# Optimization experiments

Hardware: AMD Instinct MI355X
Metric: run time of the kernel (lower is better)

Reference implementation:

```python
import math
import jax
import jax.numpy as jnp
from jax import lax
import numpy as np


D_MODEL = 1024
BATCH = 8
SEQ = 4096
DEPTH = 1

GRID_W = 64
CTX_LEN = 256
RET_HEADS = 4
RET_DK = D_MODEL // RET_HEADS
RET_DV = 2 * RET_DK
RET_CHUNK = 128
DIFF_DH = 64
DIFF_HEADS = D_MODEL // (2 * DIFF_DH)
DIFF_BLOCK = 128
D_FF = ((8 * D_MODEL // 3 + 127) // 128) * 128
CONV_W = 3
ROPE_BASE = 10000.0
LN_EPS = 1e-5
RET_Q = RET_HEADS * RET_DK
RET_V = RET_HEADS * RET_DV
DIFF_QK = DIFF_HEADS * 2 * DIFF_DH
DIFF_V = DIFF_HEADS * 2 * DIFF_DH
IN_SIZES = (RET_Q, RET_Q, RET_V, RET_V, DIFF_QK, DIFF_QK, DIFF_V, D_MODEL, D_MODEL)
N_IN = 2 * RET_Q + 2 * RET_V + 2 * DIFF_QK + DIFF_V + 2 * D_MODEL


def layer_norm(x, g, b):
    xf = x.astype(jnp.float32)
    mu = xf.mean(-1, keepdims=True)
    var = jnp.mean(jnp.square(xf - mu), -1, keepdims=True)
    return ((xf - mu) * lax.rsqrt(var + LN_EPS) * g + b).astype(x.dtype)


def axial_rope(row, col, head_dim):
    half = head_dim // 2
    inv = ROPE_BASE ** (-(jnp.arange(0, half, 2, dtype=jnp.float32) / half))
    ang = jnp.concatenate([row[:, None] * inv, col[:, None] * inv], axis=-1)
    return jnp.cos(ang), jnp.sin(ang)


def apply_rope(x, cos, sin):
    d = x.shape[-1] // 2
    x1, x2 = x[..., :d], x[..., d:]
    return jnp.concatenate([x1 * cos - x2 * sin, x2 * cos + x1 * sin], axis=-1)


def split_in(p):
    offs = np.cumsum(IN_SIZES)[:-1].tolist()
    return jnp.split(p, offs, axis=-1)


def to_heads(t, n):
    B, T, _ = t.shape
    return t.reshape(B, T, n, -1).transpose(0, 2, 1, 3)


def merge_heads(t):
    B, H, T, d = t.shape
    return t.transpose(0, 2, 1, 3).reshape(B, T, H * d)


def diff_qk_heads(t):
    B, T, _ = t.shape
    return t.reshape(B, T, DIFF_HEADS, 2, DIFF_DH).transpose(0, 2, 3, 1, 4)


def project_heads(p, rope_ret=None, rope_dif=None):
    qr, kr, vr, gr, qd, kd, vd, gate_r, gate_d = split_in(p)
    qr, kr, vr = to_heads(qr, RET_HEADS), to_heads(kr, RET_HEADS), to_heads(vr, RET_HEADS)
    qd, kd = diff_qk_heads(qd), diff_qk_heads(kd)
    vd = to_heads(vd, DIFF_HEADS)
    if rope_ret is not None:
        qr, kr = apply_rope(qr, *rope_ret), apply_rope(kr, *rope_ret)
        qd, kd = apply_rope(qd, *rope_dif), apply_rope(kd, *rope_dif)
    return (qr, kr * RET_DK ** -0.5, vr, gr, qd * DIFF_DH ** -0.5, kd, vd, gate_r, gate_d)


def retention_chunked(q, k, v, log_g, s0):
    B, H, T, _ = q.shape
    dv = v.shape[-1]
    n = T // RET_CHUNK
    pos = jnp.arange(RET_CHUNK, dtype=jnp.float32)
    rel = pos[:, None] - pos[None, :]
    d_in = jnp.where(rel >= 0, jnp.exp(jnp.maximum(rel, 0.0) * log_g[:, None, None]), 0.0)
    d_q = jnp.exp((pos + 1.0) * log_g[:, None])[..., None]
    d_k = jnp.exp((RET_CHUNK - 1.0 - pos) * log_g[:, None])[..., None]
    d_s = jnp.exp(RET_CHUNK * log_g)[:, None, None]

    def chunks(t):
        return t.reshape(B, H, n, RET_CHUNK, t.shape[-1]).transpose(2, 0, 1, 3, 4)

    def step(s, qkv):
        qc, kc, vc = qkv
        inner = jnp.einsum('bhqd,bhkd->bhqk', qc, kc) * d_in
        y = jnp.einsum('bhqk,bhkv->bhqv', inner, vc) + jnp.einsum('bhqd,bhdv->bhqv', qc, s) * d_q
        s = s * d_s + jnp.einsum('bhkd,bhkv->bhdv', kc * d_k, vc)
        return s, y

    s_fin, ys = lax.scan(step, s0, (chunks(q), chunks(k), chunks(v)))
    return ys.transpose(1, 2, 0, 3, 4).reshape(B, H, T, dv), s_fin


def context_state(k, v, log_g, reverse):
    P = k.shape[2]
    pos = jnp.arange(P, dtype=jnp.float32)
    dist = pos if reverse else (P - 1.0) - pos
    w = jnp.exp(dist[None, :] * log_g[:, None])
    return jnp.einsum('bhtd,bhtv->bhdv', k * w[None, :, :, None], v)


def flip_t(t):
    return t[:, :, ::-1]


def diff_attention(q, k, v, lam):
    B, H, _, T, d = q.shape
    nb = T // DIFF_BLOCK
    qb = q.reshape(B, H, 2, nb, DIFF_BLOCK, d).transpose(3, 0, 1, 2, 4, 5)

    def one(qblk):
        s = jnp.einsum('bhcqd,bhckd->bhcqk', qblk, k)
        p = jax.nn.softmax(s, axis=-1)
        a = p[:, :, 0] - lam * p[:, :, 1]
        return jnp.einsum('bhqk,bhkv->bhqv', a, v)

    o = lax.map(one, qb)
    return o.transpose(1, 2, 0, 3, 4).reshape(B, H, T, v.shape[-1])


def retention_readout(y, g, w):
    mu = y.mean(-1, keepdims=True)
    var = jnp.mean(jnp.square(y - mu), -1, keepdims=True)
    y = merge_heads((y - mu) * lax.rsqrt(var + LN_EPS))
    return (jax.nn.silu(g) * y) @ w


def diff_readout(o, g_sub, lam_init, w):
    o = o * lax.rsqrt(jnp.mean(jnp.square(o), -1, keepdims=True) + LN_EPS) * g_sub * (1.0 - lam_init)
    return merge_heads(o) @ w


def merge_branches(y_ret, y_dif, gate_r, gate_d, b_gate, w_o):
    gr = jax.nn.sigmoid(gate_r + b_gate[:D_MODEL])
    gd = jax.nn.sigmoid(gate_d + b_gate[D_MODEL:])
    return (gr * y_ret + gd * y_dif) @ w_o


def dwconv_centred(a, w, b):
    pad = CONV_W // 2
    T = a.shape[1]
    ap = jnp.pad(a, ((0, 0), (pad, pad), (0, 0)))
    out = b
    for j in range(CONV_W):
        out = out + ap[:, j:j + T] * w[j]
    return out


def conv_ffn(h, w_up, conv_w, conv_b, w_down):
    u, gate = jnp.split(h @ w_up, 2, axis=-1)
    u = dwconv_centred(u, conv_w, conv_b)
    return (jax.nn.gelu(u, approximate=False) * gate) @ w_down


def setup_inputs(seed: int = 0) -> dict:
    key = jax.random.key(seed)
    ks = jax.random.split(key, 24)
    L, D = DEPTH, D_MODEL
    beta = (8.0 * DEPTH) ** -0.25

    def nrm(k, shape, scale):
        return scale * jax.random.normal(k, shape, jnp.float32)

    gamma0 = 1.0 - 2.0 ** (-5.0 - np.arange(RET_HEADS, dtype=np.float32))
    logit0 = jnp.asarray(np.log(gamma0 / (1.0 - gamma0)), jnp.float32)
    return {
        'x': nrm(ks[0], (BATCH, SEQ, D), 1.0),
        'c': nrm(ks[1], (BATCH, D), 1.0),
        'ctx': nrm(ks[2], (BATCH, CTX_LEN, D), 1.0),
        'c_ctx': nrm(ks[3], (D,), 1.0),
        'ln_in_g': 1.0 + nrm(ks[4], (D,), 0.02),
        'ln_in_b': nrm(ks[5], (D,), 0.02),
        'w_mod': nrm(ks[6], (L, D, 6 * D), 0.5 * D ** -0.5),
        'b_mod': nrm(ks[7], (L, 6 * D), 0.02),
        'w_in': nrm(ks[8], (L, D, N_IN), D ** -0.5),
        'b_gate': nrm(ks[9], (L, 2 * D), 0.02),
        'ret_decay_logit': logit0 + nrm(ks[10], (L, 2, RET_HEADS), 0.1),
        'diff_lambda': nrm(ks[11], (L, 4, DIFF_DH), 0.1),
        'diff_subln_g': 1.0 + nrm(ks[12], (L, 2 * DIFF_DH), 0.02),
        'w_ret_out': nrm(ks[13], (L, RET_V, D), RET_V ** -0.5),
        'w_diff_out': nrm(ks[14], (L, DIFF_V, D), DIFF_V ** -0.5),
        'w_o': nrm(ks[15], (L, D, D), beta * D ** -0.5),
        'ln1_g': 1.0 + nrm(ks[16], (L, D), 0.02),
        'ln1_b': nrm(ks[17], (L, D), 0.02),
        'w_up': nrm(ks[18], (L, D, 2 * D_FF), D ** -0.5),
        'conv_w': nrm(ks[19], (L, CONV_W, D_FF), CONV_W ** -0.5),
        'conv_b': nrm(ks[20], (L, D_FF), 0.02),
        'w_down': nrm(ks[21], (L, D_FF, D), beta * D_FF ** -0.5),
        'ln2_g': 1.0 + nrm(ks[22], (L, D), 0.02),
        'ln2_b': nrm(ks[23], (L, D), 0.02),
    }


def reference(x, c, ctx, c_ctx, ln_in_g, ln_in_b, w_mod, b_mod, w_in, b_gate, ret_decay_logit,
              diff_lambda, diff_subln_g, w_ret_out, w_diff_out, w_o, ln1_g, ln1_b,
              w_up, conv_w, conv_b, w_down, ln2_g, ln2_b):
    f32 = jnp.float32
    dtype = x.dtype
    S = x.shape[1]
    ROWS = S // GRID_W
    row = jnp.repeat(jnp.arange(ROWS, dtype=f32), GRID_W)
    col = jnp.tile(jnp.arange(GRID_W, dtype=f32), ROWS)
    rope_ret = axial_rope(row, col, RET_DK)
    rope_dif = axial_rope(row, col, DIFF_DH)
    alpha = (2.0 * DEPTH) ** 0.25

    x = layer_norm(x, ln_in_g, ln_in_b)
    xc = layer_norm(ctx, ln_in_g, ln_in_b)
    cond = jax.nn.silu(c)
    cond_ctx = jax.nn.silu(c_ctx)

    for i in range(DEPTH):
        ctx_out = i < DEPTH - 1
        lam_init = 0.8 - 0.6 * math.exp(-0.3 * i)
        mod = cond @ w_mod[i] + b_mod[i]
        mod_c = cond_ctx @ w_mod[i] + b_mod[i]
        sh1, sc1, g1, sh2, sc2, g2 = jnp.split(mod[:, None, :], 6, axis=-1)
        sh1c, sc1c, g1c, sh2c, sc2c, g2c = jnp.split(mod_c, 6)

        lq1, lk1, lq2, lk2 = diff_lambda[i].astype(f32)
        lam = jnp.exp(jnp.sum(lq1 * lk1)) - jnp.exp(jnp.sum(lq2 * lk2)) + lam_init
        log_g = jax.nn.log_sigmoid(ret_decay_logit[i].astype(f32))

        p = ((x * (1 + sc1) + sh1) @ w_in[i]).astype(f32)
        pc = ((xc * (1 + sc1c) + sh1c) @ w_in[i]).astype(f32)
        qr, kr, vr, gr, qd, kd, vd, gate_r, gate_d = project_heads(p, rope_ret, rope_dif)
        qr_c, kr_c, vr_c, gr_c, qd_c, kd_c, vd_c, gate_r_c, gate_d_c = project_heads(pc)

        if ctx_out:
            zeros = jnp.zeros(kr_c.shape[:2] + (RET_DK, RET_DV), f32)
            yc_f, s_f = retention_chunked(qr_c, kr_c, vr_c, log_g[0], zeros)
            yc_b, s_b = retention_chunked(flip_t(qr_c), flip_t(kr_c), flip_t(vr_c), log_g[1], zeros)
            yc_ret = yc_f + flip_t(yc_b)
        else:
            s_f = context_state(kr_c, vr_c, log_g[0], reverse=False)
            s_b = context_state(kr_c, vr_c, log_g[1], reverse=True)
        y_f, _ = retention_chunked(qr, kr, vr, log_g[0], s_f)
        y_b, _ = retention_chunked(flip_t(qr), flip_t(kr), flip_t(vr), log_g[1], s_b)
        y_ret = retention_readout(y_f + flip_t(y_b), gr, w_ret_out[i])

        k_all = jnp.concatenate([kd, kd_c], axis=3)
        v_all = jnp.concatenate([vd, vd_c], axis=2)
        y_dif = diff_readout(diff_attention(qd, k_all, v_all, lam), diff_subln_g[i], lam_init, w_diff_out[i])

        y_mix = merge_branches(y_ret, y_dif, gate_r, gate_d, b_gate[i], w_o[i]).astype(dtype)
        x = layer_norm(alpha * x + g1 * y_mix, ln1_g[i], ln1_b[i])

        if ctx_out:
            yc_r = retention_readout(yc_ret, gr_c, w_ret_out[i])
            yc_d = diff_readout(diff_attention(qd_c, kd_c, vd_c, lam), diff_subln_g[i], lam_init, w_diff_out[i])
            yc_mix = merge_branches(yc_r, yc_d, gate_r_c, gate_d_c, b_gate[i], w_o[i]).astype(dtype)
            xc = layer_norm(alpha * xc + g1c * yc_mix, ln1_g[i], ln1_b[i])

        y_ff = conv_ffn(x * (1 + sc2) + sh2, w_up[i], conv_w[i], conv_b[i], w_down[i])
        x = layer_norm(alpha * x + g2 * y_ff, ln2_g[i], ln2_b[i])
        if ctx_out:
            yc_ff = conv_ffn(xc * (1 + sc2c) + sh2c, w_up[i], conv_w[i], conv_b[i], w_down[i])
            xc = layer_norm(alpha * xc + g2c * yc_ff, ln2_g[i], ln2_b[i])

    return x
```

## Files before the change

### kernel.hip

```cpp
#include <hip/hip_runtime.h>
#include <hip/hip_cooperative_groups.h>
namespace cg = cooperative_groups;
#include <cstdio>
#include <cstdint>
#include <cmath>

typedef unsigned short bf16_t;
typedef short bf16x8 __attribute__((ext_vector_type(8)));
typedef float f32x4 __attribute__((ext_vector_type(4)));

constexpr int D = 1024, NB = 8, SEQ = 4096, CTX = 256, ML = NB * SEQ  , MC = NB * CTX  , MA = ML + MC  ;
constexpr int NIN = 11264, DFF = 2816;
constexpr int C_QR = 0, C_KR = 1024, C_VR = 2048, C_GR = 4096, C_QD = 6144, C_KD = 7168, C_VD = 8192, C_GATE = 9216;
constexpr float LN_EPS = 1e-5f;
constexpr float ALPHA = 1.189207115002721f;
constexpr float LAM_INIT = 0.2f;

constexpr size_t MiB = 1u << 20;
constexpr size_t WS_MOD = 0;
constexpr size_t WS_TAB = 256 * 1024;
constexpr size_t WS_SCAL = 320 * 1024;
constexpr size_t WS_BAR = 384 * 1024;
constexpr size_t WS_STATS = 512 * 1024;
constexpr size_t WS_RS = 1 * MiB;
constexpr size_t WS_WIN = 2 * MiB;
constexpr size_t WS_WRET = 24 * MiB;
constexpr size_t WS_WDIF = 28 * MiB;
constexpr size_t WS_WO = 30 * MiB;
constexpr size_t WS_WUP = 32 * MiB;
constexpr size_t WS_WDN = 43 * MiB;
constexpr size_t WS_XM = 50 * MiB;
constexpr size_t WS_R = 118 * MiB;
constexpr size_t WS_QR = WS_R;
constexpr size_t WS_KR = WS_R + 64 * MiB;
constexpr size_t WS_VR = WS_R + 132 * MiB;
constexpr size_t WS_SST = WS_R + 272 * MiB;
constexpr size_t WS_QD = WS_R;
constexpr size_t WS_KD = WS_R + 64 * MiB;
constexpr size_t WS_VD = WS_R + 132 * MiB;
constexpr size_t WS_OD = WS_R + 200 * MiB;
constexpr size_t WS_AD = WS_R + 328 * MiB;
constexpr size_t WS_SG = WS_R;
constexpr size_t WS_MR = WS_R + 128 * MiB;
constexpr size_t WS_MB = WS_R + 256 * MiB;
constexpr size_t WS_UG = WS_R;
constexpr size_t WS_H = WS_R + 176 * MiB;
constexpr size_t WS_NEED = 512 * MiB;

__device__ __forceinline__ float bf2f(bf16_t v) { return __uint_as_float(((unsigned)v) << 16); }
__device__ __forceinline__ bf16_t f2bf(float f) { unsigned u = __float_as_uint(f); return (bf16_t)((u + 0x7fffu + ((u >> 16) & 1u)) >> 16); }
__device__ __forceinline__ float siluf(float x) { return x / (1.f + __expf(-x)); }
__device__ __forceinline__ float sigmf(float x) { return 1.f / (1.f + __expf(-x)); }
__device__ __forceinline__ float wave_sum(float v) {
#pragma unroll
    for (int o = 1; o < 64; o <<= 1) v += __shfl_xor(v, o);
    return v;
}

#define LAS __attribute__((address_space(3)))
__device__ __forceinline__ unsigned pk2(float lo, float hi) { return (unsigned)f2bf(lo) | ((unsigned)f2bf(hi) << 16); }
typedef unsigned v4u __attribute__((ext_vector_type(4)));
template <int MAP>
__device__ __forceinline__ void transpose_item(const float* __restrict__ W, int K, int N, bf16_t* __restrict__ WT, float* scr, int item, int lane) {
    const int nblk = N / 32, kb = item / nblk, nb = item % nblk, k0 = 64 * kb, n0 = 32 * nb;
    int s0 = n0;
    if (MAP == 1) { if (n0 >= C_QD && n0 < C_QD + 2048) { const int r = n0 - C_QD, t = r >> 8, p = r & 255, bj = p >> 7, qq = p & 127; s0 = C_QD + t * 256 + 64 * (qq >> 5) + 32 * bj; } }
    if (MAP == 2) { const int t = n0 >> 8, p = n0 & 255; s0 = p < 128 ? 128 * t + p : 2816 + 128 * t + (p - 128); }
#pragma unroll 8
    for (int i = 0; i < 32; ++i) { const int kk = 2 * i + (lane >> 5); scr[kk * 33 + (lane & 31)] = W[(size_t)(k0 + kk) * N + s0 + (lane & 31)]; }
    __builtin_amdgcn_s_waitcnt(0xC07F); __builtin_amdgcn_wave_barrier();
    const int c = lane & 7;
#pragma unroll
    for (int j = 0; j < 4; ++j) { const int n = (lane >> 3) + 8 * j; const float* s = scr + (8 * c) * 33 + n;
        v4u o; o.x = pk2(s[0 * 33], s[1 * 33]); o.y = pk2(s[2 * 33], s[3 * 33]); o.z = pk2(s[4 * 33], s[5 * 33]); o.w = pk2(s[6 * 33], s[7 * 33]);
        *(v4u*)(WT + (size_t)(n0 + n) * K + k0 + 8 * c) = o; }
    __builtin_amdgcn_s_waitcnt(0xC07F); __builtin_amdgcn_wave_barrier();
}


struct Ctx { int tid, lane, wave, bx, G, gw, NGW, gt, NGT; unsigned char* lds; };

__device__ __forceinline__ void d_mod(const Ctx& C, const float* __restrict__ c, const float* __restrict__ cctx, const float* __restrict__ wmod,
                                      const float* __restrict__ bmod, float* __restrict__ MOD) {
    if (C.bx >= 192) return;
    float* sc = (float*)C.lds;
    float* red = sc + 9 * 1024;
    for (int i = C.tid; i < 9 * 1024; i += 512) { const int r = i >> 10, k = i & 1023; const float v = r < 8 ? c[r * 1024 + k] : cctx[k]; sc[i] = siluf(v); }
    __syncthreads();
    for (int grp = C.bx; grp < 192; grp += C.G) {
        const int col = C.tid & 31, ks = C.tid >> 5, j = grp * 32 + col;
        float acc[9];
#pragma unroll
        for (int r = 0; r < 9; ++r) acc[r] = 0.f;
        for (int k = ks * 64; k < ks * 64 + 64; ++k) { const float w = wmod[(size_t)k * 6144 + j];
#pragma unroll
            for (int r = 0; r < 9; ++r) acc[r] += sc[r * 1024 + k] * w; }
#pragma unroll
        for (int r = 0; r < 9; ++r) red[(ks * 9 + r) * 32 + col] = acc[r];
        __syncthreads();
        if (C.tid < 288) { const int r = C.tid >> 5, cc = C.tid & 31; float a = bmod[grp * 32 + cc];
#pragma unroll
            for (int s = 0; s < 16; ++s) a += red[(s * 9 + r) * 32 + cc];
            MOD[r * 6144 + grp * 32 + cc] = a; }
        __syncthreads();
    }
}

__device__ __forceinline__ void sincos_acc(float ang, float& cs, float& sn) {
    const double TWO_PI = 6.283185307179586476925286766559;
    double a = (double)ang; const double k = rint(a / TWO_PI); double r = a - k * TWO_PI;
    const double r2 = r * r;
    double s = 1.0, c = 1.0;
#pragma unroll
    for (int n = 13; n >= 1; --n) { s = 1.0 - s * r2 / (double)((2 * n) * (2 * n + 1)); c = 1.0 - c * r2 / (double)((2 * n - 1) * (2 * n)); }
    sn = (float)(r * s); cs = (float)c;
}
__device__ __forceinline__ void d_tables(const Ctx& C, const float* __restrict__ logit, const float* __restrict__ dlam, float* __restrict__ TAB, float* __restrict__ SCAL) {
    if (C.bx == C.G - 1) {
        if (C.tid < 64) { float a = dlam[C.tid] * dlam[64 + C.tid], b = dlam[128 + C.tid] * dlam[192 + C.tid];
            a = wave_sum(a); b = wave_sum(b);
            if (C.tid == 0) SCAL[0] = expf(a) - expf(b) + LAM_INIT;
        } else if (C.tid < 72) { const float x = logit[C.tid - 64]; SCAL[1 + C.tid - 64] = fminf(x, 0.f) - log1pf(expf(-fabsf(x))); }
    }
    for (int i = C.gt; i < 64 * 64 + 64 * 16; i += C.NGT) {
        if (i < 4096) { const int p = i >> 6, f = i & 63; const float inv = powf(10000.f, -((float)(2 * f) / 128.f)); float cs, sn; sincos_acc((float)p * inv, cs, sn); TAB[i] = cs; TAB[4096 + i] = sn; }
        else { const int q = i - 4096, p = q >> 4, f = q & 15; const float inv = powf(10000.f, -((float)(2 * f) / 32.f)); float cs, sn; sincos_acc((float)p * inv, cs, sn); TAB[8192 + q] = cs; TAB[8192 + 1024 + q] = sn; }
    }
}

__device__ __forceinline__ void d_lnmod(const Ctx& C, const float* __restrict__ x, const float* __restrict__ ctx, const float* __restrict__ g, const float* __restrict__ bb,
                                        const float* __restrict__ MOD, bf16_t* __restrict__ XM, float* __restrict__ STATS) {
    const int lane = C.lane;
    for (int row = C.gw; row < MA; row += C.NGW) {
        const float* src = row < ML ? x + (size_t)row * D : ctx + (size_t)(row - ML) * D;
        const int mr = row < ML ? row / SEQ : 8;
        const float* sh = MOD + mr * 6144; const float* sc = sh + 1024;
        f32x4 v[4]; float s = 0.f;
#pragma unroll
        for (int j = 0; j < 4; ++j) { v[j] = *(const f32x4*)(src + j * 256 + lane * 4); s += (v[j].x + v[j].y) + (v[j].z + v[j].w); }
        const float mean = wave_sum(s) * (1.f / D); float s2 = 0.f;
#pragma unroll
        for (int j = 0; j < 4; ++j) { v[j] = v[j] - mean; s2 += (v[j].x * v[j].x + v[j].y * v[j].y) + (v[j].z * v[j].z + v[j].w * v[j].w); }
        const float rstd = 1.f / sqrtf(wave_sum(s2) * (1.f / D) + LN_EPS);
        if (row < ML && lane == 0) { STATS[row * 2] = mean; STATS[row * 2 + 1] = rstd; }
#pragma unroll
        for (int j = 0; j < 4; ++j) { const int c0 = j * 256 + lane * 4;
            const f32x4 gg = *(const f32x4*)(g + c0), bv = *(const f32x4*)(bb + c0), s1 = *(const f32x4*)(sc + c0), h1 = *(const f32x4*)(sh + c0);
            const f32x4 xn = v[j] * rstd * gg + bv; const f32x4 o = xn * (s1 + 1.f) + h1;
            ushort4 w; w.x = f2bf(o.x); w.y = f2bf(o.y); w.z = f2bf(o.z); w.w = f2bf(o.w);
            *(ushort4*)(XM + (size_t)row * D + c0) = w; }
    }
}

template <class Epi>
__device__ __forceinline__ void d_gemm(const Ctx& C, const bf16_t* __restrict__ A, int lda, const bf16_t* __restrict__ Bt, int ldb, int M, int N, int K, const Epi& epi) {
    const int fr = C.lane & 15, fq = C.lane >> 4, ntn = N / 256, nt = (M / 128) * ntn;
    for (int t = C.bx; t < nt; t += C.G) {
        const int row0 = (t / ntn) * 128 + (C.wave >> 2) * 64, col0 = (t % ntn) * 256 + (C.wave & 3) * 64;
        f32x4 acc[4][4];
#pragma unroll
        for (int i = 0; i < 4; ++i)
#pragma unroll
            for (int j = 0; j < 4; ++j) acc[i][j] = (f32x4){0.f, 0.f, 0.f, 0.f};
        const bf16_t* Ap = A + (size_t)(row0 + fr) * lda + fq * 8;
        const bf16_t* Bp = Bt + (size_t)(col0 + fr) * ldb + fq * 8;
        for (int k0 = 0; k0 < K; k0 += 32) {
            bf16x8 a[4], b[4];
#pragma unroll
            for (int i = 0; i < 4; ++i) { a[i] = *(const bf16x8*)(Ap + (size_t)i * 16 * lda + k0); b[i] = *(const bf16x8*)(Bp + (size_t)i * 16 * ldb + k0); }
#pragma unroll
            for (int i = 0; i < 4; ++i)
#pragma unroll
                for (int j = 0; j < 4; ++j) acc[i][j] = __builtin_amdgcn_mfma_f32_16x16x32_bf16(a[i], b[j], acc[i][j], 0, 0, 0);
        }
#pragma unroll
        for (int i = 0; i < 4; ++i)
#pragma unroll
            for (int j = 0; j < 4; ++j)
#pragma unroll
                for (int r = 0; r < 4; ++r) epi(row0 + i * 16 + fq * 4 + r, col0 + j * 16 + fr, acc[i][j][r]);
    }
}

struct EpiRetQKV { bf16_t *QR, *KR, *VR;
    __device__ __forceinline__ void operator()(int r, int c, float v) const {
        if (c < 1024) { if (r < ML) QR[(size_t)r * 1024 + c] = f2bf(v); }
        else if (c < 2048) KR[(size_t)r * 1024 + (c - 1024)] = f2bf(v * 0.0625f);
        else VR[(size_t)r * 2048 + (c - 2048)] = f2bf(v); } };
struct EpiDifQKV { bf16_t *QD, *KD, *VD;
    __device__ __forceinline__ void operator()(int r, int c, float v) const {
        if (c < 1024) { if (r < ML) QD[(size_t)r * 1024 + c] = f2bf(v * 0.125f); }
        else if (c < 2048) KD[(size_t)r * 1024 + (c - 1024)] = f2bf(v);
        else VD[(size_t)r * 1024 + (c - 2048)] = f2bf(v); } };
struct EpiGr { bf16_t* YR; const float* RS;
    __device__ __forceinline__ void operator()(int r, int c, float v) const {
        const int h = c >> 9; const float mu = RS[(r * 4 + h) * 2], rs = RS[(r * 4 + h) * 2 + 1];
        const size_t o = (size_t)r * 2048 + c; const float yn = (bf2f(YR[o]) - mu) * rs; YR[o] = f2bf(siluf(v) * yn); } };
struct EpiGate { bf16_t* SG; const float* bg;
    __device__ __forceinline__ void operator()(int r, int c, float v) const { SG[(size_t)r * 2048 + c] = f2bf(sigmf(v + bg[c])); } };
struct EpiMr { float* MR; const bf16_t* SG;
    __device__ __forceinline__ void operator()(int r, int c, float v) const { MR[(size_t)r * 1024 + c] = bf2f(SG[(size_t)r * 2048 + c]) * v; } };
struct EpiMb { bf16_t* MB; const float* MR; const bf16_t* SG;
    __device__ __forceinline__ void operator()(int r, int c, float v) const { MB[(size_t)r * 1024 + c] = f2bf(MR[(size_t)r * 1024 + c] + bf2f(SG[(size_t)r * 2048 + 1024 + c]) * v); } };
struct EpiZ1 { float* Z; const float* x; const float* STATS; const float* g; const float* b; const float* MOD;
    __device__ __forceinline__ void operator()(int r, int c, float v) const {
        const float xn = (x[(size_t)r * 1024 + c] - STATS[r * 2]) * STATS[r * 2 + 1] * g[c] + b[c];
        Z[(size_t)r * 1024 + c] = ALPHA * xn + MOD[(r / SEQ) * 6144 + 2048 + c] * v; } };
struct EpiUG { bf16_t* UG;
    __device__ __forceinline__ void operator()(int r, int c, float v) const { UG[(size_t)r * 5632 + c] = f2bf(v); } };
struct EpiZ2 { float* Z; const float* MOD;
    __device__ __forceinline__ void operator()(int r, int c, float v) const { const size_t o = (size_t)r * 1024 + c; Z[o] = ALPHA * Z[o] + MOD[(r / SEQ) * 6144 + 5120 + c] * v; } };

__device__ __forceinline__ void d_rope_ret(const Ctx& C, bf16_t* __restrict__ X, const float* __restrict__ TAB) {
    for (int idx = C.gt; idx < ML * 512; idx += C.NGT) {
        const int row = idx >> 9, p = idx & 511, h = p >> 7, j = p & 127;
        const int t = row & (SEQ - 1), pr = t >> 6, pc = t & 63;
        const int ti = j < 64 ? pr * 64 + j : pc * 64 + (j - 64);
        const float cs = TAB[ti], sn = TAB[4096 + ti];
        bf16_t* a = X + (size_t)row * 1024 + h * 256 + j;
        const float x1 = bf2f(a[0]), x2 = bf2f(a[128]);
        a[0] = f2bf(x1 * cs - x2 * sn); a[128] = f2bf(x2 * cs + x1 * sn);
    }
}
__device__ __forceinline__ void d_rope_dif(const Ctx& C, bf16_t* __restrict__ X, const float* __restrict__ TAB) {
    for (int idx = C.gt; idx < ML * 512; idx += C.NGT) {
        const int row = idx >> 9, p = idx & 511, blk = p >> 5, j = p & 31;
        const int t = row & (SEQ - 1), pr = t >> 6, pc = t & 63;
        const int ti = j < 16 ? pr * 16 + j : pc * 16 + (j - 16);
        const float cs = TAB[8192 + ti], sn = TAB[8192 + 1024 + ti];
        bf16_t* a = X + (size_t)row * 1024 + blk * 64 + j;
        const float x1 = bf2f(a[0]), x2 = bf2f(a[32]);
        a[0] = f2bf(x1 * cs - x2 * sn); a[32] = f2bf(x2 * cs + x1 * sn);
    }
}

__device__ __forceinline__ void d_ret_naive(const Ctx& C, const bf16_t* __restrict__ QR, const bf16_t* __restrict__ KR, const bf16_t* __restrict__ VR,
                                            bf16_t* __restrict__ YR, float* __restrict__ Sg, const float* __restrict__ SCAL) {
    bf16_t* qs = (bf16_t*)C.lds; bf16_t* ks = qs + 128 * 256; bf16_t* vs = ks + 128 * 256; bf16_t* Ps = qs;
    const int tid = C.tid;
    for (int bid = C.bx; bid < 256; bid += C.G) {
    const int vsl = bid & 7, h = (bid >> 3) & 3, b = bid >> 5;
    float* S = Sg + (size_t)bid * 16384;
    const float lgf = SCAL[1 + h], lgb = SCAL[5 + h];
    const int c = tid & 63, g8 = tid >> 6;
    for (int pass = 0; pass < 2; ++pass) {
        const float lg = pass ? lgb : lgf;
        for (int i = 0; i < 32; ++i) S[(g8 * 32 + i) * 64 + c] = 0.f;
        __syncthreads();
        for (int step = 0; step < 34; ++step) {
            const bool lat = step >= 2;
            int tz = 0; asm volatile("" : "+v"(tz));
            int rowbase;
            if (!lat) { const int cc = pass ? 1 - step : step; rowbase = ML + b * CTX + cc * 128; }
            else { const int n = pass ? 33 - step : step - 2; rowbase = b * SEQ + n * 128; }
            for (int p = tid; p < 128 * 32; p += 512) { const int r = p >> 5, ch = p & 31;
                *(bf16x8*)(ks + r * 256 + ch * 8) = *(const bf16x8*)(KR + (size_t)(rowbase + r) * 1024 + h * 256 + ch * 8);
                if (lat) *(bf16x8*)(qs + r * 256 + ch * 8) = *(const bf16x8*)(QR + (size_t)(rowbase + r) * 1024 + h * 256 + ch * 8); }
            for (int p = tid; p < 128 * 8; p += 512) { const int r = p >> 3, ch = p & 7;
                *(bf16x8*)(vs + r * 64 + ch * 8) = *(const bf16x8*)(VR + (size_t)(rowbase + r) * 2048 + h * 512 + vsl * 64 + ch * 8); }
            __syncthreads();
            if (lat) {
                float yacc[16];
#pragma unroll
                for (int ii = 0; ii < 16; ++ii) { const int i = g8 * 16 + ii + tz; float a = 0.f;
#pragma unroll 2
                    for (int d = 0; d < 256; ++d) a += bf2f(qs[i * 256 + d]) * bf2f(f2bf(S[d * 64 + c]));
                    yacc[ii] = a * __expf(lg * (pass ? (float)(128 - i) : (float)(i + 1))); }
                if (pass == 0) {
                    const int j = (tid & 127) + tz, g4 = tid >> 7; float pv[32];
#pragma unroll
                    for (int ii = 0; ii < 32; ++ii) { const int i = g4 * 32 + ii; float a = 0.f;
#pragma unroll 2
                        for (int d = 0; d < 256; ++d) a += bf2f(qs[i * 256 + d]) * bf2f(ks[j * 256 + d]);
                        const float m = i > j ? __expf(lgf * (float)(i - j)) : (i < j ? __expf(lgb * (float)(j - i)) : 2.f);
                        pv[ii] = a * m; }
                    __syncthreads();
#pragma unroll
                    for (int ii = 0; ii < 32; ++ii) Ps[(g4 * 32 + ii) * 128 + j] = f2bf(pv[ii]);
                    __syncthreads();
#pragma unroll
                    for (int ii = 0; ii < 16; ++ii) { const int i = g8 * 16 + ii; float a = 0.f;
#pragma unroll 2
                        for (int jj = 0; jj < 128; ++jj) a += bf2f(Ps[i * 128 + jj]) * bf2f(vs[jj * 64 + c]);
                        yacc[ii] += a; }
                }
#pragma unroll
                for (int ii = 0; ii < 16; ++ii) { const int i = g8 * 16 + ii; bf16_t* yp = YR + (size_t)(rowbase + i) * 2048 + h * 512 + vsl * 64 + c;
                    if (pass == 0) *yp = f2bf(yacc[ii]); else *yp = f2bf(bf2f(*yp) + yacc[ii]); }
            }
            const float ds = __expf(lg * 128.f);
            float acc[32];
#pragma unroll
            for (int i = 0; i < 32; ++i) acc[i] = 0.f;
#pragma unroll 1
            for (int jj = 0; jj < 128; ++jj) { const float vv = bf2f(f2bf(bf2f(vs[jj * 64 + c]) * __expf(lg * (pass ? (float)(jj + tz) : (float)(127 - jj + tz)))));
#pragma unroll
                for (int i = 0; i < 32; ++i) acc[i] += bf2f(ks[jj * 256 + g8 * 32 + i]) * vv; }
            __syncthreads();
#pragma unroll
            for (int i = 0; i < 32; ++i) { float* sp = S + (g8 * 32 + i) * 64 + c; *sp = *sp * ds + acc[i]; }
            __syncthreads();
        }
    }
    }
}

constexpr int ATTN_NAIVE_LDS = 64 * 64 * 2 + 64 * 128 * 2 + 64 * 65 * 4;
__device__ __forceinline__ void d_attn_naive(const Ctx& C, const bf16_t* __restrict__ QD, const bf16_t* __restrict__ KD, const bf16_t* __restrict__ VD, bf16_t* __restrict__ OD) {
    const int half = C.tid >> 8, tid = C.tid & 255, qi = tid >> 2, part = tid & 3;
    unsigned char* base = C.lds + half * ATTN_NAIVE_LDS;
    bf16_t* Ks = (bf16_t*)base; bf16_t* Vs = Ks + 64 * 64; float* Pm = (float*)(Vs + 64 * 128);
    for (int vb2 = C.bx; vb2 < 4096; vb2 += C.G) {
        const int vb = vb2 * 2 + half;
        const int qb = vb & 63, cc = (vb >> 6) & 1, h = (vb >> 7) & 7, b = vb >> 10;
        const int qrow = b * SEQ + qb * 64 + qi;
        float q[64];
#pragma unroll
        for (int d = 0; d < 64; ++d) q[d] = bf2f(QD[(size_t)qrow * 1024 + h * 128 + cc * 64 + d]);
        float o[32];
#pragma unroll
        for (int e = 0; e < 32; ++e) o[e] = 0.f;
        float m = -1e30f, l = 0.f;
        for (int kt = 0; kt < 68; ++kt) {
            const int krow0 = kt < 64 ? b * SEQ + kt * 64 : ML + b * CTX + (kt - 64) * 64;
            for (int p = tid; p < 64 * 8; p += 256) { const int r = p >> 3, ch = p & 7; *(bf16x8*)(Ks + r * 64 + ch * 8) = *(const bf16x8*)(KD + (size_t)(krow0 + r) * 1024 + h * 128 + cc * 64 + ch * 8); }
            for (int p = tid; p < 64 * 16; p += 256) { const int r = p >> 4, ch = p & 15; *(bf16x8*)(Vs + r * 128 + ch * 8) = *(const bf16x8*)(VD + (size_t)(krow0 + r) * 1024 + h * 128 + ch * 8); }
            __syncthreads();
            float s[16]; float mx = -1e30f;
#pragma unroll
            for (int jj = 0; jj < 16; ++jj) { const int j = part * 16 + jj; float a = 0.f;
#pragma unroll
                for (int d = 0; d < 64; ++d) a += q[d] * bf2f(Ks[j * 64 + d]);
                s[jj] = a; mx = fmaxf(mx, a); }
            mx = fmaxf(mx, __shfl_xor(mx, 1)); mx = fmaxf(mx, __shfl_xor(mx, 2));
            const float mn = fmaxf(m, mx), al = __expf(m - mn); m = mn;
            float ps = 0.f;
#pragma unroll
            for (int jj = 0; jj < 16; ++jj) { const float p = __expf(s[jj] - mn); ps += p; Pm[qi * 65 + part * 16 + jj] = bf2f(f2bf(p)); }
            l = l * al + ps;
#pragma unroll
            for (int e = 0; e < 32; ++e) o[e] *= al;
            __syncthreads();
            for (int j = 0; j < 64; ++j) { const float p = Pm[qi * 65 + j];
#pragma unroll
                for (int e = 0; e < 32; ++e) o[e] += p * bf2f(Vs[j * 128 + part * 32 + e]); }
            __syncthreads();
        }
        l += __shfl_xor(l, 1); l += __shfl_xor(l, 2);
        const float il = 1.f / l;
#pragma unroll
        for (int e = 0; e < 32; ++e) OD[(size_t)qrow * 2048 + h * 256 + cc * 128 + part * 32 + e] = f2bf(o[e] * il);
    }
}

__device__ __forceinline__ void d_prep_diff(const Ctx& C, const bf16_t* __restrict__ OD, const float* __restrict__ gsub, const float* __restrict__ SCAL, bf16_t* __restrict__ AD) {
    const int t = C.tid & 255, h = t >> 5, l = t & 31; const float lam = SCAL[0];
    for (int r2 = C.bx; r2 < ML / 2; r2 += C.G) {
        const int row = r2 * 2 + (C.tid >> 8);
        float a[4]; float ss = 0.f;
#pragma unroll
        for (int i = 0; i < 4; ++i) { const int e = l * 4 + i; a[i] = bf2f(OD[(size_t)row * 2048 + h * 256 + e]) - lam * bf2f(OD[(size_t)row * 2048 + h * 256 + 128 + e]); ss += a[i] * a[i]; }
#pragma unroll
        for (int o = 1; o < 32; o <<= 1) ss += __shfl_xor(ss, o);
        const float rs = 1.f / sqrtf(ss * (1.f / 128.f) + LN_EPS);
#pragma unroll
        for (int i = 0; i < 4; ++i) { const int e = l * 4 + i; AD[(size_t)row * 1024 + h * 128 + e] = f2bf(a[i] * rs * gsub[e] * (1.f - LAM_INIT)); }
    }
}
__device__ __forceinline__ void d_ret_stats(const Ctx& C, const bf16_t* __restrict__ YR, float* __restrict__ RS) {
    for (int it = C.gw; it < ML * 4; it += C.NGW) {
        const int row = it >> 2, h = it & 3;
        float v[8]; float s = 0.f;
#pragma unroll
        for (int i = 0; i < 8; ++i) { v[i] = bf2f(YR[(size_t)row * 2048 + h * 512 + C.lane * 8 + i]); s += v[i]; }
        const float mu = wave_sum(s) * (1.f / 512.f); float s2 = 0.f;
#pragma unroll
        for (int i = 0; i < 8; ++i) { const float d = v[i] - mu; s2 += d * d; }
        const float var = wave_sum(s2) * (1.f / 512.f);
        if (C.lane == 0) { RS[it * 2] = mu; RS[it * 2 + 1] = 1.f / sqrtf(var + LN_EPS); }
    }
}

__device__ __forceinline__ void d_ln_rows(const Ctx& C, float* __restrict__ Z, const float* __restrict__ g, const float* __restrict__ bb, const float* __restrict__ MOD, bf16_t* __restrict__ XM) {
    const int lane = C.lane;
    for (int row = C.gw; row < ML; row += C.NGW) {
        float* src = Z + (size_t)row * D;
        f32x4 v[4]; float s = 0.f;
#pragma unroll
        for (int j = 0; j < 4; ++j) { v[j] = *(const f32x4*)(src + j * 256 + lane * 4); s += (v[j].x + v[j].y) + (v[j].z + v[j].w); }
        const float mean = wave_sum(s) * (1.f / D); float s2 = 0.f;
#pragma unroll
        for (int j = 0; j < 4; ++j) { v[j] = v[j] - mean; s2 += (v[j].x * v[j].x + v[j].y * v[j].y) + (v[j].z * v[j].z + v[j].w * v[j].w); }
        const float rstd = 1.f / sqrtf(wave_sum(s2) * (1.f / D) + LN_EPS);
        const float* sh = MOD + (row / SEQ) * 6144 + 3072; const float* sc = sh + 1024;
#pragma unroll
        for (int j = 0; j < 4; ++j) { const int c0 = j * 256 + lane * 4;
            const f32x4 gg = *(const f32x4*)(g + c0), bv = *(const f32x4*)(bb + c0);
            const f32x4 xn = v[j] * rstd * gg + bv; *(f32x4*)(src + c0) = xn;
            if (XM) { const f32x4 s1 = *(const f32x4*)(sc + c0), h1 = *(const f32x4*)(sh + c0); const f32x4 o = xn * (s1 + 1.f) + h1;
                ushort4 w; w.x = f2bf(o.x); w.y = f2bf(o.y); w.z = f2bf(o.z); w.w = f2bf(o.w); *(ushort4*)(XM + (size_t)row * D + c0) = w; } }
    }
}

__device__ __forceinline__ void d_convgate(const Ctx& C, const bf16_t* __restrict__ UG, int row_off, const float* __restrict__ cw, const float* __restrict__ cb, bf16_t* __restrict__ H) {
    for (int idx = C.gt; idx < (ML / 2) * DFF; idx += C.NGT) {
        const int lr = idx / DFF, f = idx % DFF, row = row_off + lr, t = row & (SEQ - 1);
        const int uc = (f >> 7) * 256 + (f & 127);
        float u = cb[f] + cw[DFF + f] * bf2f(UG[(size_t)lr * 5632 + uc]);
        if (t > 0) u += cw[f] * bf2f(UG[(size_t)(lr - 1) * 5632 + uc]);
        if (t < SEQ - 1) u += cw[2 * DFF + f] * bf2f(UG[(size_t)(lr + 1) * 5632 + uc]);
        const float ge = 0.5f * u * (1.f + erff(u * 0.70710678118654752f));
        H[(size_t)row * DFF + f] = f2bf(ge * bf2f(UG[(size_t)lr * 5632 + uc + 128]));
    }
}

namespace pg8 {
#define PG8_LAS __attribute__((address_space(3)))
typedef unsigned short bf16_t;
typedef short bf16x8 __attribute__((ext_vector_type(8)));
typedef float f32x4 __attribute__((ext_vector_type(4)));
typedef unsigned u32x4 __attribute__((ext_vector_type(4)));
constexpr int BM = 256, BK = 64, HALF = 128, HTB = HALF * BK * 2  , STAGE_BYTES = 8 * HTB, NXCD = 8, WGM = 8;

__host__ __device__ __forceinline__ int lds_byte(int r, int c) { const int st = (r >> 4) * 2 + (c >> 5), rr = r & 15, cc = c & 31, ob = rr * 64 + cc * 2; return st * 1024 + (ob ^ (((ob >> 9) & 1) << 5)); }
__host__ __device__ __forceinline__ void stage_rc(int b, int& R, int& C) { const int st = b / 1024, sb = b % 1024, swz = sb ^ (((sb >> 9) & 1) << 5); R = (st >> 1) * 16 + swz / 64; C = (st & 1) * 32 + (swz % 64) / 2; }
__host__ __device__ __forceinline__ int perm32(int rho) { const int n = rho >> 4, i = rho & 15; return 8 * (i >> 2) + 4 * n + (i & 3); }

struct Unit { int pm, pn; };
struct Gemm { const bf16_t* A; const bf16_t* Bt; int M, N, K; };

struct StaticOrder {
    int nM, nN, nwg, G, c;
    __host__ __device__ void init(int M, int N, int G_, int c_) { nM = M / BM; nN = N / BM; nwg = nM * nN; G = G_; c = c_; }
    __host__ __device__ bool next(int i, Unit& u) const {
        const long L = (long)i * G + c; if (L >= nwg) return false;
        int wgid = (int)L; { const int q = nwg / NXCD, r = nwg % NXCD, xcd = wgid % NXCD, off = wgid / NXCD; wgid = (xcd < r ? xcd * (q + 1) : r * (q + 1) + (xcd - r) * q) + off; }
        const int nig = WGM * nN, gid = wgid / nig, fm = gid * WGM, gsz = (nM - fm) < WGM ? (nM - fm) : WGM;
        u.pm = fm + ((wgid % nig) % gsz); u.pn = (wgid % nig) / gsz; return true;
    }
    __device__ __forceinline__ void a_ready(const Unit&) const {}
    __device__ __forceinline__ void done(const Unit&) const {}
};

template <class Epi, class Sched, bool ALIGN_EPI = false, bool SP2 = false>
__device__ __forceinline__ void gemm_phase(PG8_LAS unsigned char* lds, const Gemm g, const Sched& S, const Epi& E) {
    int tid_ = threadIdx.x; asm volatile("" : "+v"(tid_));
    const int tid = tid_, wid = __builtin_amdgcn_readfirstlane(tid >> 6), lane = tid & 63, wr = wid >> 2, wc = wid & 3, fr = lane & 15, fq = lane >> 4;
    const int K = g.K, nt = K / BK;
    unsigned voffA[2], voffB[2];
#pragma unroll
    for (int i = 0; i < 2; ++i) { int R, C; stage_rc(tid * 16 + i * 8192, R, C); const int Rb = Epi::PERM ? ((R & ~31) + perm32(R & 31)) : R;
        voffA[i] = (unsigned)(R * K + C) * 2u; voffB[i] = (unsigned)(Rb * K + C) * 2u; }
    const size_t kstep = (size_t)(BK * 2);
    const size_t hstep = (size_t)HALF * K * 2;
    const size_t tstep = 2 * hstep;
    const unsigned ldsw = (unsigned)wid * 1024u;
    const int aoff = lds_byte(wr * 64 + fr, fq * 8), boff = lds_byte(wc * 32 + fr, fq * 8);
#define PG8_SA(b, h) (((b) * 2 + (h)) * HTB)
#define PG8_SB(b, h) ((4 + (b) * 2 + (h)) * HTB)
#define PG8_STAGE(bufoff, gbase, voff) do { _Pragma("unroll") for (int _i = 0; _i < 2; ++_i) \
        __builtin_amdgcn_global_load_lds((const unsigned*)((const char*)(gbase) + (voff)[_i]), (PG8_LAS unsigned*)(lds + (bufoff) + ldsw + _i * 8192), 16, 0, 0); } while (0)
#define PG8_LDA(dst, b, h) do { _Pragma("unroll") for (int m = 0; m < 4; ++m) _Pragma("unroll") for (int k = 0; k < 2; ++k) dst[m][k] = *(const PG8_LAS bf16x8*)(lds + PG8_SA(b, h) + aoff + m * 2048 + k * 1024); } while (0)
#define PG8_LDB(dst, b, h) do { _Pragma("unroll") for (int n = 0; n < 2; ++n) _Pragma("unroll") for (int k = 0; k < 2; ++k) dst[n][k] = *(const PG8_LAS bf16x8*)(lds + PG8_SB(b, h) + boff + n * 2048 + k * 1024); } while (0)
#define PG8_MMA(ai, bj, At, Bt) do { __builtin_amdgcn_s_setprio(1); _Pragma("unroll") for (int m = 0; m < 4; ++m) _Pragma("unroll") for (int n = 0; n < 2; ++n) _Pragma("unroll") for (int k = 0; k < 2; ++k) \
        acc[ai][bj][m][n] = __builtin_amdgcn_mfma_f32_16x16x32_bf16(Bt[n][k], At[m][k], acc[ai][bj][m][n], 0, 0, 0); __builtin_amdgcn_s_setprio(0); } while (0)
#define PG8_WAIT_V(n) asm volatile("s_waitcnt vmcnt(" #n ")" ::: "memory")
#define PG8_WAIT_L(n) asm volatile("s_waitcnt lgkmcnt(" #n ")" ::: "memory")
#define PG8_BAR __builtin_amdgcn_s_barrier()
#define PG8_SCHED __builtin_amdgcn_sched_barrier(0)
    Unit cur, nxt; int ui = 0;
    if (!S.next(0, cur)) return;
    f32x4 acc[2][2][4][2];
#pragma unroll
    for (int a = 0; a < 2; ++a)
#pragma unroll
        for (int b = 0; b < 2; ++b)
#pragma unroll
            for (int m = 0; m < 4; ++m)
#pragma unroll
                for (int n = 0; n < 2; ++n) acc[a][b][m][n] = (f32x4){0.f, 0.f, 0.f, 0.f};
    bf16x8 At[4][2], B0[2][2], B1[2][2];
    const char* cA = (const char*)g.A + (size_t)cur.pm * tstep; const char* cB = (const char*)g.Bt + (size_t)cur.pn * tstep;
    S.a_ready(cur);
    if constexpr (SP2) {
        PG8_STAGE(PG8_SB(0, 0), cB, voffB); PG8_STAGE(PG8_SB(0, 1), cB + hstep, voffB); PG8_STAGE(PG8_SA(0, 0), cA, voffA); PG8_STAGE(PG8_SA(0, 1), cA + hstep, voffA);
        if (wr == 1) PG8_BAR;
        PG8_WAIT_V(2); PG8_BAR;
        PG8_STAGE(PG8_SB(1, 0), cB + kstep, voffB); PG8_STAGE(PG8_SA(1, 0), cA + kstep, voffA); PG8_STAGE(PG8_SB(1, 1), cB + hstep + kstep, voffB);
        PG8_WAIT_V(6); PG8_BAR;
    } else {
        PG8_STAGE(PG8_SB(0, 0), cB, voffB); PG8_STAGE(PG8_SA(0, 0), cA, voffA); PG8_STAGE(PG8_SB(0, 1), cB + hstep, voffB); PG8_STAGE(PG8_SA(0, 1), cA + hstep, voffA);
        if (wr == 1) PG8_BAR;
        PG8_WAIT_V(4); PG8_BAR;
        PG8_STAGE(PG8_SB(1, 0), cB + kstep, voffB); PG8_STAGE(PG8_SA(1, 0), cA + kstep, voffA); PG8_STAGE(PG8_SB(1, 1), cB + hstep + kstep, voffB);
        PG8_WAIT_V(6); PG8_BAR;
    }
    for (;;) {
        const bool has_next = S.next(ui + 1, nxt);
        const char* nA = has_next ? (const char*)g.A + (size_t)nxt.pm * tstep : cA; const char* nB = has_next ? (const char*)g.Bt + (size_t)nxt.pn * tstep : cB;
        for (int t = 0; t < nt; t += 2) {
            const bool last = (t == nt - 2);
            const char* a1 = cA + (size_t)(t + 1) * kstep;
            const char* a2 = last ? nA : cA + (size_t)(t + 2) * kstep; const char* b2 = last ? nB : cB + (size_t)(t + 2) * kstep;
            const char* a3 = a2 + kstep; const char* b3 = b2 + kstep;
            if (last && has_next) S.a_ready(nxt);
            if constexpr (SP2) {
            PG8_LDB(B0, 0, 0); PG8_LDB(B1, 0, 1); PG8_SCHED; PG8_LDA(At, 0, 0); PG8_STAGE(PG8_SA(1, 1), a1 + hstep, voffA);
            PG8_WAIT_V(8); PG8_WAIT_L(0); PG8_BAR; PG8_MMA(0, 0, At, B0); PG8_MMA(0, 1, At, B1); PG8_BAR; PG8_SCHED;
            PG8_LDA(At, 0, 1); PG8_STAGE(PG8_SB(0, 0), b2, voffB); PG8_STAGE(PG8_SB(0, 1), b2 + hstep, voffB); PG8_STAGE(PG8_SA(0, 0), a2, voffA);
            PG8_WAIT_V(8); PG8_WAIT_L(0); PG8_BAR; PG8_MMA(1, 0, At, B0); PG8_MMA(1, 1, At, B1); PG8_BAR; PG8_SCHED;
            PG8_LDB(B0, 1, 0); PG8_LDB(B1, 1, 1); PG8_SCHED; PG8_LDA(At, 1, 0); PG8_STAGE(PG8_SA(0, 1), a2 + hstep, voffA);
            PG8_WAIT_V(8); PG8_WAIT_L(0); PG8_BAR; PG8_MMA(0, 0, At, B0); PG8_MMA(0, 1, At, B1); PG8_BAR; PG8_SCHED;
            PG8_LDA(At, 1, 1); PG8_STAGE(PG8_SB(1, 0), b3, voffB); PG8_STAGE(PG8_SB(1, 1), b3 + hstep, voffB); PG8_STAGE(PG8_SA(1, 0), a3, voffA);
            PG8_WAIT_V(8); PG8_WAIT_L(0); PG8_BAR; PG8_MMA(1, 0, At, B0); PG8_MMA(1, 1, At, B1); PG8_BAR; PG8_SCHED;
            } else {
            PG8_LDB(B0, 0, 0); PG8_SCHED; PG8_LDA(At, 0, 0); PG8_STAGE(PG8_SA(1, 1), a1 + hstep, voffA);
            PG8_WAIT_L(8); PG8_BAR; PG8_WAIT_L(0); PG8_MMA(0, 0, At, B0); PG8_BAR; PG8_SCHED;
            PG8_LDB(B1, 0, 1); PG8_STAGE(PG8_SB(0, 0), b2, voffB);
            PG8_BAR; PG8_WAIT_L(0); PG8_MMA(0, 1, At, B1); PG8_BAR;
            PG8_LDA(At, 0, 1); PG8_STAGE(PG8_SA(0, 0), a2, voffA);
            PG8_BAR; PG8_WAIT_L(0); PG8_MMA(1, 0, At, B0); PG8_BAR; PG8_SCHED;
            PG8_STAGE(PG8_SB(0, 1), b2 + hstep, voffB);
            PG8_WAIT_V(6); PG8_BAR; PG8_MMA(1, 1, At, B1); PG8_BAR;
            PG8_LDB(B0, 1, 0); PG8_SCHED; PG8_LDA(At, 1, 0); PG8_STAGE(PG8_SA(0, 1), a2 + hstep, voffA);
            PG8_WAIT_L(8); PG8_BAR; PG8_WAIT_L(0); PG8_MMA(0, 0, At, B0); PG8_BAR; PG8_SCHED;
            PG8_LDB(B1, 1, 1); PG8_STAGE(PG8_SB(1, 0), b3, voffB);
            PG8_BAR; PG8_WAIT_L(0); PG8_MMA(0, 1, At, B1); PG8_BAR;
            PG8_LDA(At, 1, 1); PG8_STAGE(PG8_SA(1, 0), a3, voffA);
            PG8_BAR; PG8_WAIT_L(0); PG8_MMA(1, 0, At, B0); PG8_BAR; PG8_SCHED;
            PG8_STAGE(PG8_SB(1, 1), b3 + hstep, voffB);
            PG8_WAIT_V(6); PG8_BAR; PG8_MMA(1, 1, At, B1); PG8_BAR;
            }
        }
        if constexpr (ALIGN_EPI) { if (wr == 0) PG8_BAR; }
        if constexpr (!Epi::AFTER_DRAIN) { E(acc, cur, wr, wc, fr, fq); S.done(cur); }
        if (!has_next) break;
#pragma unroll
        for (int a = 0; a < 2; ++a)
#pragma unroll
            for (int b = 0; b < 2; ++b)
#pragma unroll
                for (int m = 0; m < 4; ++m)
#pragma unroll
                    for (int n = 0; n < 2; ++n) acc[a][b][m][n] = (f32x4){0.f, 0.f, 0.f, 0.f};
        cur = nxt; cA = nA; cB = nB; ++ui;
        if constexpr (ALIGN_EPI) { if (wr == 1) PG8_BAR; }
    }
    PG8_WAIT_V(0);
    if constexpr (!ALIGN_EPI) { if (wr == 0) PG8_BAR; }
    PG8_BAR;
    if constexpr (Epi::AFTER_DRAIN) { E.fused(acc, cur, wr, wc, fr, fq, lds, wid, lane); S.done(cur); }
#undef PG8_SA
#undef PG8_SB
#undef PG8_STAGE
#undef PG8_LDA
#undef PG8_LDB
#undef PG8_MMA
#undef PG8_WAIT_V
#undef PG8_WAIT_L
#undef PG8_BAR
#undef PG8_SCHED
}
}


typedef unsigned u32x4 __attribute__((ext_vector_type(4)));
typedef float f32x2_t __attribute__((ext_vector_type(2))); typedef __bf16 bf16x2_t __attribute__((ext_vector_type(2)));
__device__ __forceinline__ unsigned cvtpk(float lo, float hi) { f32x2_t v = {lo, hi}; bf16x2_t b = __builtin_convertvector(v, bf16x2_t); return __builtin_bit_cast(unsigned, b); }
__device__ __forceinline__ u32x4 pack8(const f32x4& a, const f32x4& b) { u32x4 w; w.x = cvtpk(a[0], a[1]); w.y = cvtpk(a[2], a[3]); w.z = cvtpk(b[0], b[1]); w.w = cvtpk(b[2], b[3]); return w; }
__device__ __forceinline__ void unpack8(const u32x4& w, f32x4& a, f32x4& b) {
    a[0] = __uint_as_float(w.x << 16); a[1] = __uint_as_float(w.x & 0xffff0000u); a[2] = __uint_as_float(w.y << 16); a[3] = __uint_as_float(w.y & 0xffff0000u);
    b[0] = __uint_as_float(w.z << 16); b[1] = __uint_as_float(w.z & 0xffff0000u); b[2] = __uint_as_float(w.w << 16); b[3] = __uint_as_float(w.w & 0xffff0000u); }
typedef const f32x4 (&AccT)[2][2][4][2];
#define EPI_ROWS for (int ai = 0; ai < 2; ++ai) _Pragma("unroll") for (int m = 0; m < 4; ++m)

struct FEpiRetQKV { static constexpr bool PERM = true, AFTER_DRAIN = false; bf16_t *QR, *KR, *VR; const float* TAB;
    __device__ __forceinline__ void operator()(AccT acc, const pg8::Unit& u, int wr, int wc, int fr, int fq) const {
        const int row0 = u.pm * 256 + wr * 64 + fr, j0 = wc * 32 + 8 * fq;
        if (u.pn < 8) {
            const bool isq = u.pn < 4; const int h = u.pn & 3;
            if (isq && u.pm >= ML / 256) return;
            bf16_t* dst = (isq ? QR : KR) + h * 256 + j0; const float sc = isq ? 1.f : 0.0625f;
#pragma unroll
            EPI_ROWS { const int row = row0 + ai * 128 + m * 16;
                f32x4 c0 = {1.f, 1.f, 1.f, 1.f}, c1 = c0, s0 = {0.f, 0.f, 0.f, 0.f}, s1 = s0;
                if (row < ML) { const int t = row & (SEQ - 1), p = (j0 < 64) ? (t >> 6) : (t & 63); const float* tp = TAB + p * 64 + (j0 & 63);
                    c0 = *(const f32x4*)tp; c1 = *(const f32x4*)(tp + 4); s0 = *(const f32x4*)(tp + 4096); s1 = *(const f32x4*)(tp + 4100); }
                const f32x4 x1a = acc[ai][0][m][0], x1b = acc[ai][0][m][1], x2a = acc[ai][1][m][0], x2b = acc[ai][1][m][1];
                const f32x4 o1a = (x1a * c0 - x2a * s0) * sc, o1b = (x1b * c1 - x2b * s1) * sc, o2a = (x2a * c0 + x1a * s0) * sc, o2b = (x2b * c1 + x1b * s1) * sc;
                bf16_t* rp = dst + (size_t)row * 1024; *(u32x4*)rp = pack8(o1a, o1b); *(u32x4*)(rp + 128) = pack8(o2a, o2b); }
        } else {
            bf16_t* dst = VR + (u.pn - 8) * 256 + j0;
#pragma unroll
            EPI_ROWS { bf16_t* rp = dst + (size_t)(row0 + ai * 128 + m * 16) * 2048; *(u32x4*)rp = pack8(acc[ai][0][m][0], acc[ai][0][m][1]); *(u32x4*)(rp + 128) = pack8(acc[ai][1][m][0], acc[ai][1][m][1]); }
        }
    } };
constexpr float QSCALE = 0.125f;
struct FEpiDifQKV { static constexpr bool PERM = true, AFTER_DRAIN = false; bf16_t *QD, *KD, *VD; const float* TAB;
    __device__ __forceinline__ void operator()(AccT acc, const pg8::Unit& u, int wr, int wc, int fr, int fq) const {
        const int row0 = u.pm * 256 + wr * 64 + fr, j0 = wc * 32 + 8 * fq;
        if (u.pn < 8) {
            const bool isq = u.pn < 4; const int tl = u.pn & 3;
            if (isq && u.pm >= ML / 256) return;
            const int dd0 = 8 * fq;
            bf16_t* dst = (isq ? QD : KD) + tl * 256 + wc * 64 + dd0; const float sc = isq ? QSCALE : 1.f;
#pragma unroll
            EPI_ROWS { const int row = row0 + ai * 128 + m * 16;
                f32x4 c0 = {1.f, 1.f, 1.f, 1.f}, c1 = c0, s0 = {0.f, 0.f, 0.f, 0.f}, s1 = s0;
                if (row < ML) { const int t = row & (SEQ - 1), p = (dd0 < 16) ? (t >> 6) : (t & 63); const float* tp = TAB + 8192 + p * 16 + (dd0 & 15);
                    c0 = *(const f32x4*)tp; c1 = *(const f32x4*)(tp + 4); s0 = *(const f32x4*)(tp + 1024); s1 = *(const f32x4*)(tp + 1028); }
                const f32x4 x1a = acc[ai][0][m][0], x1b = acc[ai][0][m][1], x2a = acc[ai][1][m][0], x2b = acc[ai][1][m][1];
                const f32x4 o1a = (x1a * c0 - x2a * s0) * sc, o1b = (x1b * c1 - x2b * s1) * sc, o2a = (x2a * c0 + x1a * s0) * sc, o2b = (x2b * c1 + x1b * s1) * sc;
                bf16_t* rp = dst + (size_t)row * 1024; *(u32x4*)rp = pack8(o1a, o1b); *(u32x4*)(rp + 32) = pack8(o2a, o2b); }
        } else {
            bf16_t* dst = VD + (u.pn - 8) * 256 + j0;
#pragma unroll
            EPI_ROWS { bf16_t* rp = dst + (size_t)(row0 + ai * 128 + m * 16) * 1024; *(u32x4*)rp = pack8(acc[ai][0][m][0], acc[ai][0][m][1]); *(u32x4*)(rp + 128) = pack8(acc[ai][1][m][0], acc[ai][1][m][1]); }
        }
    } };
__device__ __forceinline__ f32x4 silu4(const f32x4& v) { f32x4 r; r[0] = siluf(v[0]); r[1] = siluf(v[1]); r[2] = siluf(v[2]); r[3] = siluf(v[3]); return r; }
__device__ __forceinline__ f32x4 sigm4(const f32x4& v) { f32x4 r; r[0] = sigmf(v[0]); r[1] = sigmf(v[1]); r[2] = sigmf(v[2]); r[3] = sigmf(v[3]); return r; }
struct FEpiGr { static constexpr bool PERM = true, AFTER_DRAIN = false; bf16_t* YR; const float* RS;
    __device__ __forceinline__ void operator()(AccT acc, const pg8::Unit& u, int wr, int wc, int fr, int fq) const {
        const int row0 = u.pm * 256 + wr * 64 + fr, j0 = wc * 32 + 8 * fq, h = u.pn >> 1;
#pragma unroll
        EPI_ROWS { const int row = row0 + ai * 128 + m * 16; const float mu = RS[(row * 4 + h) * 2], rs = RS[(row * 4 + h) * 2 + 1];
            bf16_t* rp = YR + (size_t)row * 2048 + u.pn * 256 + j0;
#pragma unroll
            for (int bj = 0; bj < 2; ++bj) { f32x4 ya, yb; unpack8(*(const u32x4*)(rp + bj * 128), ya, yb);
                *(u32x4*)(rp + bj * 128) = pack8(silu4(acc[ai][bj][m][0]) * ((ya - mu) * rs), silu4(acc[ai][bj][m][1]) * ((yb - mu) * rs)); } }
    } };
struct FEpiGate { static constexpr bool PERM = true, AFTER_DRAIN = false; bf16_t* SG; const float* bg;
    __device__ __forceinline__ void operator()(AccT acc, const pg8::Unit& u, int wr, int wc, int fr, int fq) const {
        const int row0 = u.pm * 256 + wr * 64 + fr, c0 = u.pn * 256 + wc * 32 + 8 * fq;
        f32x4 bv[2][2];
#pragma unroll
        for (int bj = 0; bj < 2; ++bj) { bv[bj][0] = *(const f32x4*)(bg + c0 + bj * 128); bv[bj][1] = *(const f32x4*)(bg + c0 + bj * 128 + 4); }
#pragma unroll
        EPI_ROWS { bf16_t* rp = SG + (size_t)(row0 + ai * 128 + m * 16) * 2048 + c0;
#pragma unroll
            for (int bj = 0; bj < 2; ++bj) *(u32x4*)(rp + bj * 128) = pack8(sigm4(acc[ai][bj][m][0] + bv[bj][0]), sigm4(acc[ai][bj][m][1] + bv[bj][1])); }
    } };
struct FEpiMr { static constexpr bool PERM = true, AFTER_DRAIN = false; float* MR; const bf16_t* SG;
    __device__ __forceinline__ void operator()(AccT acc, const pg8::Unit& u, int wr, int wc, int fr, int fq) const {
        const int row0 = u.pm * 256 + wr * 64 + fr, c0 = u.pn * 256 + wc * 32 + 8 * fq;
#pragma unroll
        EPI_ROWS { const int row = row0 + ai * 128 + m * 16;
#pragma unroll
            for (int bj = 0; bj < 2; ++bj) { f32x4 ga, gb; unpack8(*(const u32x4*)(SG + (size_t)row * 2048 + c0 + bj * 128), ga, gb);
                float* op = MR + (size_t)row * 1024 + c0 + bj * 128; *(f32x4*)op = ga * acc[ai][bj][m][0]; *(f32x4*)(op + 4) = gb * acc[ai][bj][m][1]; } }
    } };
struct FEpiMb { static constexpr bool PERM = true, AFTER_DRAIN = false; bf16_t* MB; const float* MR; const bf16_t* SG;
    __device__ __forceinline__ void operator()(AccT acc, const pg8::Unit& u, int wr, int wc, int fr, int fq) const {
        const int row0 = u.pm * 256 + wr * 64 + fr, c0 = u.pn * 256 + wc * 32 + 8 * fq;
#pragma unroll
        EPI_ROWS { const int row = row0 + ai * 128 + m * 16;
#pragma unroll
            for (int bj = 0; bj < 2; ++bj) { f32x4 ga, gb; unpack8(*(const u32x4*)(SG + (size_t)row * 2048 + 1024 + c0 + bj * 128), ga, gb);
                const float* ip = MR + (size_t)row * 1024 + c0 + bj * 128;
                *(u32x4*)(MB + (size_t)row * 1024 + c0 + bj * 128) = pack8(*(const f32x4*)ip + ga * acc[ai][bj][m][0], *(const f32x4*)(ip + 4) + gb * acc[ai][bj][m][1]); } }
    } };
struct FEpiZ1 { static constexpr bool PERM = true, AFTER_DRAIN = false; float* Z; const float* x; const float* STATS; const float* g; const float* b; const float* MOD;
    __device__ __forceinline__ void operator()(AccT acc, const pg8::Unit& u, int wr, int wc, int fr, int fq) const {
        const int row0 = u.pm * 256 + wr * 64 + fr, c0 = u.pn * 256 + wc * 32 + 8 * fq;
        const float* g1 = MOD + (u.pm / (SEQ / 256)) * 6144 + 2048;
#pragma unroll
        for (int bj = 0; bj < 2; ++bj)
#pragma unroll
            for (int n = 0; n < 2; ++n) { const int c = c0 + bj * 128 + n * 4; const f32x4 gg = *(const f32x4*)(g + c), bb = *(const f32x4*)(b + c), gm = *(const f32x4*)(g1 + c);
#pragma unroll
                EPI_ROWS { const int row = row0 + ai * 128 + m * 16; const float mu = STATS[row * 2], rs = STATS[row * 2 + 1];
                    const f32x4 xv = *(const f32x4*)(x + (size_t)row * 1024 + c); const f32x4 xn = (xv - mu) * rs * gg + bb;
                    *(f32x4*)(Z + (size_t)row * 1024 + c) = xn * ALPHA + gm * acc[ai][bj][m][n]; } }
    } };
struct FEpiUG { static constexpr bool PERM = true, AFTER_DRAIN = false; bf16_t* UG;
    __device__ __forceinline__ void operator()(AccT acc, const pg8::Unit& u, int wr, int wc, int fr, int fq) const {
        const int row0 = u.pm * 256 + wr * 64 + fr, c0 = u.pn * 256 + wc * 32 + 8 * fq;
#pragma unroll
        EPI_ROWS { bf16_t* rp = UG + (size_t)(row0 + ai * 128 + m * 16) * 5632 + c0; *(u32x4*)rp = pack8(acc[ai][0][m][0], acc[ai][0][m][1]); *(u32x4*)(rp + 128) = pack8(acc[ai][1][m][0], acc[ai][1][m][1]); }
    } };
struct FEpiZ2 { static constexpr bool PERM = true, AFTER_DRAIN = false; float* Z; const float* MOD;
    __device__ __forceinline__ void operator()(AccT acc, const pg8::Unit& u, int wr, int wc, int fr, int fq) const {
        const int row0 = u.pm * 256 + wr * 64 + fr, c0 = u.pn * 256 + wc * 32 + 8 * fq;
        const float* g2 = MOD + (u.pm / (SEQ / 256)) * 6144 + 5120;
#pragma unroll
        for (int bj = 0; bj < 2; ++bj)
#pragma unroll
            for (int n = 0; n < 2; ++n) { const int c = c0 + bj * 128 + n * 4; const f32x4 gm = *(const f32x4*)(g2 + c);
#pragma unroll
                EPI_ROWS { float* zp = Z + (size_t)(row0 + ai * 128 + m * 16) * 1024 + c; *(f32x4*)zp = *(const f32x4*)zp * ALPHA + gm * acc[ai][bj][m][n]; } }
    } };
template <class Epi> __device__ __forceinline__ void fast_gemm(unsigned char* lds, const bf16_t* A, const bf16_t* Bt, int M, int N, int K, const Epi& E) {
    pg8::Gemm g{A, Bt, M, N, K}; pg8::StaticOrder S; S.init(M, N, (int)gridDim.x, (int)blockIdx.x);
    pg8::gemm_phase<Epi, pg8::StaticOrder, true, true>((PG8_LAS unsigned char*)lds, g, S, E);
    __syncthreads();
}

namespace fa {
using bf16x8 = __attribute__((ext_vector_type(8))) short;
using s16x4  = __attribute__((ext_vector_type(4))) short;
using f32x16 = __attribute__((ext_vector_type(16))) float;
using u32x4  = __attribute__((ext_vector_type(4))) unsigned;
constexpr int NW = 8, QBLK = 32, KVBLK = 64, LD = 1024, NT = 68;
constexpr float THR = 8.f;
constexpr int SHM_V = KVBLK * 128 * 2, SHM_K = KVBLK * 64 * 2;
constexpr int OFF_K = 2 * SHM_V, OFF_WS = OFF_K + 2 * SHM_K, OFF_OST = OFF_WS + NW * 64 * 4, SHM_ATTN = OFF_OST + NW * 8192;
#define KSWZ64(row, colB) ((row) * 128 + ((colB) ^ ((((row) >> 1) & 7) << 4)))
#define SBAR() __builtin_amdgcn_sched_barrier(0)
__device__ __forceinline__ int crow(int r, int hi) { return (r & 3) + 8 * (r >> 2) + 4 * hi; }
__device__ __forceinline__ unsigned cvtpk(float lo, float hi) { unsigned r; asm volatile("v_cvt_pk_bf16_f32 %0, %1, %2" : "=v"(r) : "v"(lo), "v"(hi)); return r; }
__device__ __forceinline__ void partialSM(f32x16& p0, f32x16& p1, float& m_reg, float& mn, float& alpha) {
  constexpr float C = 1.4426950408889634f;
  float pmax = p0[0];
#pragma unroll
  for (int r = 1; r < 16; ++r) pmax = fmaxf(pmax, p0[r]);
#pragma unroll
  for (int r = 0; r < 16; ++r) pmax = fmaxf(pmax, p1[r]);
  { auto rr = __builtin_amdgcn_permlane32_swap(__float_as_uint(pmax), __float_as_uint(pmax), false, false);
    pmax = fmaxf(__uint_as_float(rr[0]), __uint_as_float(rr[1])); }
  if (__builtin_expect(__all(pmax - m_reg <= THR), 1)) { mn = m_reg; alpha = 1.f; }
  else { mn = fmaxf(m_reg, pmax); alpha = __builtin_amdgcn_exp2f((m_reg - mn) * C); m_reg = mn; }
  float mnC = -mn * C;
#pragma unroll
  for (int r = 0; r < 16; ++r) p0[r] = fmaf(p0[r], C, mnC);
#pragma unroll
  for (int r = 0; r < 16; ++r) p1[r] = fmaf(p1[r], C, mnC);
#pragma unroll
  for (int r = 0; r < 16; ++r) p0[r] = __builtin_amdgcn_exp2f(p0[r]);
}
__device__ __forceinline__ void finishSM(f32x16& p0, f32x16& p1, float alpha, float& l_reg, bf16x8& pa0, bf16x8& pa1, bf16x8& pa2, bf16x8& pa3) {
#pragma unroll
  for (int r = 0; r < 16; ++r) p1[r] = __builtin_amdgcn_exp2f(p1[r]);
  float ps = 0;
#pragma unroll
  for (int r = 0; r < 16; ++r) ps += p0[r];
#pragma unroll
  for (int r = 0; r < 16; ++r) ps += p1[r];
  { auto rr = __builtin_amdgcn_permlane32_swap(__float_as_uint(ps), __float_as_uint(ps), false, false);
    ps = __uint_as_float(rr[0]) + __uint_as_float(rr[1]); }
  l_reg = l_reg * alpha + ps;
#define PK4(P, BASE, OUT) do { unsigned a0 = cvtpk(P[BASE + 0], P[BASE + 1]), a1 = cvtpk(P[BASE + 2], P[BASE + 3]);   \
    unsigned b0 = cvtpk(P[BASE + 4], P[BASE + 5]), b1 = cvtpk(P[BASE + 6], P[BASE + 7]);                              \
    auto r0 = __builtin_amdgcn_permlane32_swap(a0, b0, false, false); auto r1 = __builtin_amdgcn_permlane32_swap(a1, b1, false, false); \
    u32x4 w = {r0[0], r1[0], r0[1], r1[1]}; OUT = *reinterpret_cast<bf16x8*>(&w); } while (0)
  PK4(p0, 0, pa0); PK4(p0, 8, pa1); PK4(p1, 0, pa2); PK4(p1, 8, pa3);
#undef PK4
}
__device__ __forceinline__ void qkt(f32x16& p0, f32x16& p1, const char* Ks, const bf16x8* qr, int r32, int hi) {
  p0 = f32x16{}; p1 = f32x16{};
#pragma unroll
  for (int d0 = 0; d0 < 4; ++d0) { const int cb = (d0 * 16 + hi * 8) * 2;
    bf16x8 b0 = *reinterpret_cast<const bf16x8*>(Ks + KSWZ64(r32, cb));
    bf16x8 b1 = *reinterpret_cast<const bf16x8*>(Ks + KSWZ64(32 + r32, cb));
    p0 = __builtin_amdgcn_mfma_f32_32x32x16_bf16(b0, qr[d0], p0, 0, 0, 0);
    p1 = __builtin_amdgcn_mfma_f32_32x32x16_bf16(b1, qr[d0], p1, 0, 0, 0); }
}
__device__ __forceinline__ int v_st(int k, int c) { const int kk = (k & ~0xC) | ((k & 4) << 1) | ((k & 8) >> 1); return ((kk >> 3) * 4 + (c >> 5)) * 512 + ((kk & 7) * 32 + (c & 31)) * 2; }
__device__ __forceinline__ int v_rd_base(int lane) { return ((lane & 3) << 3) | (((lane >> 2) & 3) << 6) | (((lane >> 4) & 1) << 5) | (((lane >> 5) & 1) << 8); }
constexpr int v_rd_off(int d0, int ks, int half) { return d0 * 512 + ks * 4096 + half * 2048; }
template <int OFF> __device__ __forceinline__ s16x4 tr_read(int vb) { s16x4 r; asm volatile("ds_read_b64_tr_b16 %0, %1 offset:%2" : "=&v"(r) : "v"(vb), "i"(OFF) : "memory"); return r; }
template <int D0> __device__ __forceinline__ void pv_one(f32x16& od, int vb, bf16x8 pa0, bf16x8 pa1, bf16x8 pa2, bf16x8 pa3) {
  const s16x4 l0 = tr_read<v_rd_off(D0, 0, 0)>(vb), h0 = tr_read<v_rd_off(D0, 0, 1)>(vb), l1 = tr_read<v_rd_off(D0, 1, 0)>(vb), h1 = tr_read<v_rd_off(D0, 1, 1)>(vb);
  const s16x4 l2 = tr_read<v_rd_off(D0, 2, 0)>(vb), h2 = tr_read<v_rd_off(D0, 2, 1)>(vb), l3 = tr_read<v_rd_off(D0, 3, 0)>(vb), h3 = tr_read<v_rd_off(D0, 3, 1)>(vb);
  asm volatile("s_waitcnt lgkmcnt(0)" ::: "memory"); SBAR();
#define PK(L, H) (bf16x8){L[0], L[1], L[2], L[3], H[0], H[1], H[2], H[3]}
  od = __builtin_amdgcn_mfma_f32_32x32x16_bf16(pa0, PK(l0, h0), od, 0, 0, 0);
  od = __builtin_amdgcn_mfma_f32_32x32x16_bf16(pa1, PK(l1, h1), od, 0, 0, 0);
  od = __builtin_amdgcn_mfma_f32_32x32x16_bf16(pa2, PK(l2, h2), od, 0, 0, 0);
  od = __builtin_amdgcn_mfma_f32_32x32x16_bf16(pa3, PK(l3, h3), od, 0, 0, 0);
#undef PK
}
__device__ __forceinline__ void pv_d0(f32x16* o, int vb, bf16x8 pa0, bf16x8 pa1, bf16x8 pa2, bf16x8 pa3) {
  pv_one<0>(o[0], vb, pa0, pa1, pa2, pa3); pv_one<1>(o[1], vb, pa0, pa1, pa2, pa3); pv_one<2>(o[2], vb, pa0, pa1, pa2, pa3); pv_one<3>(o[3], vb, pa0, pa1, pa2, pa3);
}

__device__ __forceinline__ void attn_unit(int b, int h, int qb, const bf16_t* __restrict__ QD, const bf16_t* __restrict__ KD, const bf16_t* __restrict__ VD, bf16_t* __restrict__ AD,
                                          float lam, const float* __restrict__ gsub, char* lds) {
  int tid_ = threadIdx.x; asm volatile("" : "+v"(tid_));
  const int tid = tid_, wid = tid >> 6, lane = tid & 63, r32 = lane & 31, hi = lane >> 5;
  char* V_lds = lds; char* K_lds = lds + OFF_K;
  float* ws = (float*)(lds + OFF_WS) + wid * 64; float* li_l = ws; float* al_l = ws + 32;
  char* ost = lds + OFF_OST + wid * 8192;
  const long qrow0 = (long)b * SEQ + qb * 256;
  const int sr = tid >> 4, sc = (tid & 15) * 8, vst0 = v_st(sr, sc);
  const int kr = tid >> 3, kc = (tid & 7) * 8, kst = KSWZ64(kr, kc * 2);
  const int koff = kr * LD + kc, voff = sr * LD + sc;
  const int vb0 = (int)(uintptr_t)V_lds + v_rd_base(lane);
#pragma unroll 1
  for (int c = 0; c < 2; ++c) {
    float m_reg = -1e30f, l_reg = 0; f32x16 o[4] = {}; bf16x8 qr[4];
    const bf16_t* Qw = QD + (qrow0 + wid * QBLK + r32) * LD + h * 128 + c * 64 + hi * 8;
#pragma unroll
    for (int d0 = 0; d0 < 4; ++d0) qr[d0] = *reinterpret_cast<const bf16x8*>(Qw + d0 * 16);
    const bf16_t* Kl = KD + (long)b * SEQ * LD + h * 128 + c * 64;
    const bf16_t* Kc = KD + ((long)ML + b * CTX) * LD + h * 128 + c * 64;
    const bf16_t* Vl = VD + (long)b * SEQ * LD + h * 128;
    const bf16_t* Vc = VD + ((long)ML + b * CTX) * LD + h * 128;
    constexpr int SDEPTH = 1;
    struct { bf16x8 vs0, vs1, ks; } sr_[SDEPTH];
#define SLOAD(i, j) do { const long to_ = ((j) < 64) ? (long)(j) * (64 * LD) : (long)((j) - 64) * (64 * LD); const bf16_t* kp_ = ((j) < 64 ? Kl : Kc) + to_; const bf16_t* vp_ = ((j) < 64 ? Vl : Vc) + to_; \
    sr_[i].vs0 = *reinterpret_cast<const bf16x8*>(vp_ + voff); sr_[i].vs1 = *reinterpret_cast<const bf16x8*>(vp_ + voff + 32 * LD); sr_[i].ks = *reinterpret_cast<const bf16x8*>(kp_ + koff); } while (0)
#define SWRITE(bb, i) do { *(bf16x8*)(V_lds + (bb) * SHM_V + vst0) = sr_[i].vs0; *(bf16x8*)(V_lds + (bb) * SHM_V + vst0 + 8192) = sr_[i].vs1; *(bf16x8*)(K_lds + (bb) * SHM_K + kst) = sr_[i].ks; } while (0)
#define SWAIT() do { if constexpr (SDEPTH == 2) asm volatile("s_waitcnt vmcnt(3)" ::: "memory"); else asm volatile("s_waitcnt vmcnt(0)" ::: "memory"); } while (0)
#define RESC(a) do { if (__any((a) < 1.f)) { if (hi == 0) al_l[r32] = (a); asm volatile("s_waitcnt lgkmcnt(0)" ::: "memory"); \
    _Pragma("unroll") for (int d = 0; d < 4; ++d) _Pragma("unroll") for (int r = 0; r < 16; ++r) o[d][r] *= al_l[crow(r, hi)]; } } while (0)
    f32x16 pA0, pA1, pB0, pB1; float mnA, mnB, alA, alB; bf16x8 pa0, pa1, pa2, pa3;
    constexpr int SE = 0, SO = SDEPTH - 1;
    SLOAD(SE, 0); asm volatile("s_waitcnt vmcnt(0)" ::: "memory"); SWRITE(0, SE); __syncthreads();
    qkt(pA0, pA1, K_lds, qr, r32, hi); partialSM(pA0, pA1, m_reg, mnA, alA);
    SLOAD(SO, 1); if constexpr (SDEPTH == 2) SLOAD(SE, 2);
    SWAIT(); SWRITE(1, SO); __syncthreads();
    for (int j = 1; j + 1 < NT; j += 2) {
      SBAR(); qkt(pB0, pB1, K_lds + SHM_K, qr, r32, hi);
      finishSM(pA0, pA1, alA, l_reg, pa0, pa1, pa2, pa3); SBAR();
      SLOAD(SO, j + SDEPTH); SBAR();
      pv_d0(o, vb0, pa0, pa1, pa2, pa3); partialSM(pB0, pB1, m_reg, mnB, alB);
      __syncthreads(); SWAIT(); SWRITE(0, SE);
      RESC(alB); __syncthreads();
      SBAR(); qkt(pA0, pA1, K_lds, qr, r32, hi);
      finishSM(pB0, pB1, alB, l_reg, pa0, pa1, pa2, pa3); SBAR();
      if (SDEPTH == 1 || j + 3 < NT) SLOAD(SE, j + 1 + SDEPTH); SBAR();
      pv_d0(o, vb0 + SHM_V, pa0, pa1, pa2, pa3); partialSM(pA0, pA1, m_reg, mnA, alA);
      __syncthreads(); SWAIT(); SWRITE(1, SO);
      RESC(alA); __syncthreads();
    }
    SBAR(); qkt(pB0, pB1, K_lds + SHM_K, qr, r32, hi);
    finishSM(pA0, pA1, alA, l_reg, pa0, pa1, pa2, pa3); SBAR();
    pv_d0(o, vb0, pa0, pa1, pa2, pa3); partialSM(pB0, pB1, m_reg, mnB, alB);
    __syncthreads(); RESC(alB);
    finishSM(pB0, pB1, alB, l_reg, pa0, pa1, pa2, pa3); SBAR();
    pv_d0(o, vb0 + SHM_V, pa0, pa1, pa2, pa3);
#undef SLOAD
#undef SWRITE
#undef SWAIT
#undef RESC
    if (hi == 0) li_l[r32] = l_reg; asm volatile("s_waitcnt lgkmcnt(0)" ::: "memory");
    float rli[16];
#pragma unroll
    for (int r = 0; r < 16; ++r) rli[r] = __builtin_amdgcn_rcpf(li_l[crow(r, hi)]);
    unsigned* pst = (unsigned*)ost;
    if (c == 0) {
#pragma unroll
      for (int d0 = 0; d0 < 4; ++d0)
#pragma unroll
        for (int rp = 0; rp < 8; ++rp) pst[(d0 * 8 + rp) * 64 + lane] = cvtpk(o[d0][2 * rp] * rli[2 * rp], o[d0][2 * rp + 1] * rli[2 * rp + 1]);
    } else {
#pragma unroll
      for (int d0 = 0; d0 < 4; ++d0)
#pragma unroll
        for (int rp = 0; rp < 8; ++rp) { const unsigned w = pst[(d0 * 8 + rp) * 64 + lane];
          o[d0][2 * rp] = __uint_as_float(w << 16) - lam * (o[d0][2 * rp] * rli[2 * rp]); o[d0][2 * rp + 1] = __uint_as_float(w & 0xffff0000u) - lam * (o[d0][2 * rp + 1] * rli[2 * rp + 1]); }
      asm volatile("s_waitcnt lgkmcnt(0)" ::: "memory");
      float* stf = (float*)ost;
      const int ch = lane & 15, rq = lane >> 4;
      f32x4 g0 = *(const f32x4*)(gsub + ch * 8), g1 = *(const f32x4*)(gsub + ch * 8 + 4); g0 = g0 * (1.f - LAM_INIT); g1 = g1 * (1.f - LAM_INIT);
#pragma unroll
      for (int rh = 0; rh < 2; ++rh) {
#pragma unroll
        for (int rr = 0; rr < 8; ++rr) { const int lr = (rr & 3) + 8 * (rr >> 2) + 4 * hi;
#pragma unroll
          for (int d0 = 0; d0 < 4; ++d0) stf[lr * 128 + d0 * 32 + r32] = o[d0][rh * 8 + rr]; }
        asm volatile("s_waitcnt lgkmcnt(0)" ::: "memory");
#pragma unroll
        for (int i = 0; i < 4; ++i) { const int row = i * 4 + rq;
          f32x4 v0 = *(const f32x4*)(stf + row * 128 + ch * 8), v1 = *(const f32x4*)(stf + row * 128 + ch * 8 + 4);
          float ss = (v0[0] * v0[0] + v0[1] * v0[1]) + (v0[2] * v0[2] + v0[3] * v0[3]) + (v1[0] * v1[0] + v1[1] * v1[1]) + (v1[2] * v1[2] + v1[3] * v1[3]);
          ss += __shfl_xor(ss, 1); ss += __shfl_xor(ss, 2); ss += __shfl_xor(ss, 4); ss += __shfl_xor(ss, 8);
          const float rs = 1.f / sqrtf(ss * (1.f / 128.f) + LN_EPS);
          v0 = v0 * rs * g0; v1 = v1 * rs * g1;
          u32x4 w; w.x = cvtpk(v0[0], v0[1]); w.y = cvtpk(v0[2], v0[3]); w.z = cvtpk(v1[0], v1[1]); w.w = cvtpk(v1[2], v1[3]);
          *(u32x4*)(AD + (qrow0 + wid * QBLK + rh * 16 + row) * LD + h * 128 + ch * 8) = w; }
        asm volatile("s_waitcnt lgkmcnt(0)" ::: "memory");
      }
    }
    __syncthreads();
  }
}
#undef KSWZ64
#undef SBAR
}
__device__ __forceinline__ void d_attn_fast(const Ctx& C, const bf16_t* __restrict__ QD, const bf16_t* __restrict__ KD, const bf16_t* __restrict__ VD, bf16_t* __restrict__ AD,
                                            const float* __restrict__ SCAL, const float* __restrict__ gsub) {
  const float lam = SCAL[0];
  const int vcu = (C.G % 8 == 0) ? (C.bx % 8) * (C.G / 8) + C.bx / 8 : C.bx;
  for (int i = 0; (long)i * C.G + vcu < 1024; ++i) {
    int bh, qb;
    if (C.G == 256) { bh = (vcu >> 5) * 8 + i * 2 + ((vcu & 31) >> 4); qb = vcu & 15; }
    else { const int L = i * C.G + vcu; bh = L >> 4; qb = L & 15; }
    fa::attn_unit(bh >> 3, bh & 7, qb, QD, KD, VD, AD, lam, gsub, (char*)C.lds);
  }
}

namespace rt {
typedef __attribute__((address_space(3))) unsigned char* lptr;
typedef short v4i16_t __attribute__((ext_vector_type(4)));
typedef unsigned u32x2 __attribute__((ext_vector_type(2)));
constexpr int RSQ = 544, RSV = 160;
constexpr int O_Q = 0, O_K = 64 * RSQ, O_ST = 2 * 64 * RSQ, O_V = 3 * 64 * RSQ, O_VP = O_V + 64 * RSV, O_P = O_VP + 64 * RSV, O_END = O_P + 64 * RSV;
constexpr int NSTEP = 68;
__device__ __forceinline__ bf16x8 ld128(lptr p) { return *(const __attribute__((address_space(3))) bf16x8*)p; }
__device__ __forceinline__ bf16x8 trfrag(lptr lo, lptr hi) {
    const v4i16_t a = __builtin_amdgcn_ds_read_tr16_b64_v4i16((__attribute__((address_space(3))) v4i16_t*)lo), b = __builtin_amdgcn_ds_read_tr16_b64_v4i16((__attribute__((address_space(3))) v4i16_t*)hi);
    return (bf16x8){a[0], a[1], a[2], a[3], b[0], b[1], b[2], b[3]}; }
__device__ __forceinline__ u32x2 pack4(const f32x4& v) { u32x2 w; w.x = cvtpk(v[0], v[1]); w.y = cvtpk(v[2], v[3]); return w; }
#define MFMA16(a, b, c) __builtin_amdgcn_mfma_f32_16x16x32_bf16((a), (b), (c), 0, 0, 0)

__device__ __forceinline__ void ret_stream(int b, int h, int vs, const bf16_t* __restrict__ QR, const bf16_t* __restrict__ KR, const bf16_t* __restrict__ VR, bf16_t* __restrict__ YR,
                                           const float* __restrict__ SCAL, unsigned char* lds_) {
    int tid_ = threadIdx.x; asm volatile("" : "+v"(tid_));
    const int tid = tid_, w = __builtin_amdgcn_readfirstlane(tid >> 6), lane = tid & 63, fr = lane & 15, fq = lane >> 4;
    const lptr lds = (lptr)lds_;
    const float L2E = 1.4426950408889634f, lgf2 = SCAL[1 + h] * L2E, lgb2 = SCAL[5 + h] * L2E;
    const int ct = w & 3, it0 = 2 * (w >> 2), jt = w & 3;
    const int qrow = tid >> 5, qch = tid & 31, vrow = tid >> 3, vch = tid & 7;
    const int li4 = (fr >> 2), lip = (fr & 3);
    const lptr pS = lds + O_ST + (16 * ct + fr) * RSQ + 16 * fq;
    const lptr pQ0 = lds + O_Q + (16 * it0 + fr) * RSQ + 16 * fq, pQ1 = pQ0 + 16 * RSQ;
    const lptr pK = lds + O_K + (16 * jt + fr) * RSQ + 16 * fq;
    const lptr pPw = lds + O_P + (16 * it0 + fr) * RSV + (16 * jt + 4 * fq) * 2;
    const lptr pPr = lds + O_P + (16 * it0 + fr) * RSV + (4 * fq) * 2;
    const lptr pVt = lds + O_V + (4 * fq + li4) * RSV + (16 * ct + 4 * lip) * 2;
    const lptr pKt = lds + O_K + (4 * fq + li4) * RSQ + (32 * w + 4 * lip) * 2;
    const lptr pVPt = lds + O_VP + (4 * fq + li4) * RSV + (4 * lip) * 2;
    const lptr pSTw = lds + O_ST + fr * RSQ + (32 * w + 4 * fq) * 2;
#pragma unroll 1
    for (int pass = 0; pass < 2; ++pass) {
        const float lg2 = pass ? lgb2 : lgf2, ds = __builtin_amdgcn_exp2f(lg2 * 64.f);
        const float dkv = __builtin_amdgcn_exp2f(lg2 * (pass ? (float)vrow : (float)(63 - vrow)));
        float dq[2], msk[2][4];
#pragma unroll
        for (int t = 0; t < 2; ++t) { const int i = 16 * (it0 + t) + fr; dq[t] = __builtin_amdgcn_exp2f(lg2 * (pass ? (float)(64 - i) : (float)(i + 1)));
#pragma unroll
            for (int r = 0; r < 4; ++r) { const int j = 16 * jt + 4 * fq + r, dd = i - j; msk[t][r] = dd > 0 ? __builtin_amdgcn_exp2f(lgf2 * (float)dd) : (dd < 0 ? __builtin_amdgcn_exp2f(lgb2 * (float)(-dd)) : 2.f); } }
        f32x4 S[2][4];
#pragma unroll
        for (int dt = 0; dt < 2; ++dt)
#pragma unroll
            for (int c4 = 0; c4 < 4; ++c4) S[dt][c4] = (f32x4){0.f, 0.f, 0.f, 0.f};
        bf16x8 stq[4], stk[4], stv;
#define RT_ROWBASE(step, rb, lat) do { if ((step) < 4) { const int cc_ = pass ? 3 - (step) : (step); rb = ML + b * CTX + cc_ * 64; lat = false; } \
            else { const int n_ = pass ? (NSTEP - 1) - (step) : (step) - 4; rb = b * SEQ + n_ * 64; lat = true; } } while (0)
#define RT_LOAD(step) do { int rb_; bool lat_; RT_ROWBASE(step, rb_, lat_); \
            _Pragma("unroll") for (int k = 0; k < 4; ++k) { stk[k] = *(const bf16x8*)(KR + (size_t)(rb_ + qrow + 16 * k) * 1024 + h * 256 + qch * 8); \
                if (lat_) stq[k] = *(const bf16x8*)(QR + (size_t)(rb_ + qrow + 16 * k) * 1024 + h * 256 + qch * 8); } \
            stv = *(const bf16x8*)(VR + (size_t)(rb_ + vrow) * 2048 + h * 512 + vs * 64 + vch * 8); } while (0)
#define RT_WRITE(step) do { int rb_; bool lat_; RT_ROWBASE(step, rb_, lat_); (void)rb_; \
            _Pragma("unroll") for (int k = 0; k < 4; ++k) { *(__attribute__((address_space(3))) bf16x8*)(lds + O_K + (qrow + 16 * k) * RSQ + qch * 16) = stk[k]; \
                if (lat_) *(__attribute__((address_space(3))) bf16x8*)(lds + O_Q + (qrow + 16 * k) * RSQ + qch * 16) = stq[k]; } \
            *(__attribute__((address_space(3))) bf16x8*)(lds + O_V + vrow * RSV + vch * 16) = stv; \
            { f32x4 a_, b_; unpack8(__builtin_bit_cast(u32x4, stv), a_, b_); a_ = a_ * dkv; b_ = b_ * dkv; const u32x4 w_ = pack8(a_, b_); \
              *(__attribute__((address_space(3))) u32x4*)(lds + O_VP + vrow * RSV + vch * 16) = w_; } } while (0)
        RT_LOAD(0); RT_WRITE(0);
#pragma unroll 1
        for (int step = 0; step < NSTEP; ++step) {
            int rowbase; bool lat; RT_ROWBASE(step, rowbase, lat);
            __syncthreads();
            if (step + 1 < NSTEP) RT_LOAD(step + 1);
            if (lat) {
                bf16_t* yp0 = YR + (size_t)(rowbase + 16 * it0 + fr) * 2048 + h * 512 + vs * 64 + 16 * ct + 4 * fq; bf16_t* yp1 = yp0 + (size_t)16 * 2048;
                u32x2 yo0 = {0u, 0u}, yo1 = {0u, 0u};
                if (pass) { yo0 = *(const u32x2*)yp0; yo1 = *(const u32x2*)yp1; }
                f32x4 ay0 = {0.f, 0.f, 0.f, 0.f}, ay1 = ay0, ap0 = ay0, ap1 = ay0;
#pragma unroll
                for (int ks = 0; ks < 8; ++ks) {
                    const bf16x8 as = ld128(pS + 64 * ks), q0 = ld128(pQ0 + 64 * ks), q1 = ld128(pQ1 + 64 * ks);
                    ay0 = MFMA16(as, q0, ay0); ay1 = MFMA16(as, q1, ay1);
                    if (pass == 0) { const bf16x8 ak = ld128(pK + 64 * ks); ap0 = MFMA16(ak, q0, ap0); ap1 = MFMA16(ak, q1, ap1); }
                }
                ay0 = ay0 * dq[0]; ay1 = ay1 * dq[1];
                if (pass == 0) {
#pragma unroll
                    for (int r = 0; r < 4; ++r) { ap0[r] *= msk[0][r]; ap1[r] *= msk[1][r]; }
                    *(__attribute__((address_space(3))) u32x2*)(pPw) = pack4(ap0); *(__attribute__((address_space(3))) u32x2*)(pPw + 16 * RSV) = pack4(ap1);
                    __syncthreads();
#pragma unroll
                    for (int ks = 0; ks < 2; ++ks) {
                        const bf16x8 av = trfrag(pVt + ks * 32 * RSV, pVt + ks * 32 * RSV + 16 * RSV);
                        const u32x2 l0 = *(const __attribute__((address_space(3))) u32x2*)(pPr + ks * 64), h0 = *(const __attribute__((address_space(3))) u32x2*)(pPr + ks * 64 + 32);
                        const u32x2 l1 = *(const __attribute__((address_space(3))) u32x2*)(pPr + 16 * RSV + ks * 64), h1 = *(const __attribute__((address_space(3))) u32x2*)(pPr + 16 * RSV + ks * 64 + 32);
                        const u32x4 b0 = {l0.x, l0.y, h0.x, h0.y}, b1 = {l1.x, l1.y, h1.x, h1.y};
                        ay0 = MFMA16(av, __builtin_bit_cast(bf16x8, b0), ay0); ay1 = MFMA16(av, __builtin_bit_cast(bf16x8, b1), ay1);
                    }
                    *(u32x2*)yp0 = pack4(ay0); *(u32x2*)yp1 = pack4(ay1);
                } else {
                    f32x4 o0, o1;
                    o0[0] = __uint_as_float(yo0.x << 16); o0[1] = __uint_as_float(yo0.x & 0xffff0000u); o0[2] = __uint_as_float(yo0.y << 16); o0[3] = __uint_as_float(yo0.y & 0xffff0000u);
                    o1[0] = __uint_as_float(yo1.x << 16); o1[1] = __uint_as_float(yo1.x & 0xffff0000u); o1[2] = __uint_as_float(yo1.y << 16); o1[3] = __uint_as_float(yo1.y & 0xffff0000u);
                    *(u32x2*)yp0 = pack4(ay0 + o0); *(u32x2*)yp1 = pack4(ay1 + o1);
                }
            }
#pragma unroll
            for (int dt = 0; dt < 2; ++dt)
#pragma unroll
                for (int c4 = 0; c4 < 4; ++c4) S[dt][c4] = S[dt][c4] * ds;
#pragma unroll
            for (int ks = 0; ks < 2; ++ks) {
                bf16x8 ak[2], bv[4];
#pragma unroll
                for (int dt = 0; dt < 2; ++dt) ak[dt] = trfrag(pKt + dt * 32 + ks * 32 * RSQ, pKt + dt * 32 + ks * 32 * RSQ + 16 * RSQ);
#pragma unroll
                for (int c4 = 0; c4 < 4; ++c4) bv[c4] = trfrag(pVPt + c4 * 32 + ks * 32 * RSV, pVPt + c4 * 32 + ks * 32 * RSV + 16 * RSV);
#pragma unroll
                for (int dt = 0; dt < 2; ++dt)
#pragma unroll
                    for (int c4 = 0; c4 < 4; ++c4) S[dt][c4] = MFMA16(ak[dt], bv[c4], S[dt][c4]);
            }
            __syncthreads();
#pragma unroll
            for (int dt = 0; dt < 2; ++dt)
#pragma unroll
                for (int c4 = 0; c4 < 4; ++c4) *(__attribute__((address_space(3))) u32x2*)(pSTw + c4 * 16 * RSQ + dt * 32) = pack4(S[dt][c4]);
            if (step + 1 < NSTEP) RT_WRITE(step + 1);
        }
        __syncthreads();
#undef RT_ROWBASE
#undef RT_LOAD
#undef RT_WRITE
    }
}
#undef MFMA16
}
__device__ __forceinline__ void d_ret_fast(const Ctx& C, const bf16_t* __restrict__ QR, const bf16_t* __restrict__ KR, const bf16_t* __restrict__ VR, bf16_t* __restrict__ YR, const float* __restrict__ SCAL) {
    for (int sid = C.bx; sid < 256; sid += C.G) rt::ret_stream(sid >> 5, (sid >> 3) & 3, sid & 7, QR, KR, VR, YR, SCAL, C.lds);
}


typedef __attribute__((address_space(1))) unsigned gu32;
#define RLX_AGENT __ATOMIC_RELAXED, __HIP_MEMORY_SCOPE_AGENT
#define XB_TMO      128
#define XB_XCNT(j)  (256  + 64 * (j))
#define XB_XSUB(j)  (1280 + 64 * (j))
#define XB_XGEN(j)  (2304 + 64 * (j))
#define XB_TOP      3328
#define XB_TOPGEN   3392
#define XCD_BAR_WORDS 3456
#define XB_SPIN_CAP (1u << 18)

__device__ __forceinline__ unsigned xb_ld(unsigned* p)              { return __hip_atomic_load(p, __ATOMIC_RELAXED, __HIP_MEMORY_SCOPE_AGENT); }
__device__ __forceinline__ unsigned xb_add(unsigned* p, unsigned v) { return __hip_atomic_fetch_add(p, v, __ATOMIC_RELAXED, __HIP_MEMORY_SCOPE_AGENT); }
__device__ __forceinline__ unsigned xb_xcc_id() { return (unsigned)__builtin_amdgcn_s_getreg((3 << 11) | 20) & 0xFu; }
#define XB_SPIN(cond, bar) do { unsigned _sp = 0; while (cond) { __builtin_amdgcn_s_sleep(1); \
    if ((++_sp & 255u) == 0u) { if (xb_ld(&(bar)[XB_TMO])) break; if (_sp > XB_SPIN_CAP) { atomicAdd(&(bar)[XB_TMO], 1u); break; } } } } while (0)

struct XcdBarrier {
    unsigned* bar; unsigned x;
    volatile LAS unsigned* st;
};

__device__ __forceinline__ XcdBarrier xcd_barrier_post(unsigned* bar, volatile LAS unsigned* st) {
    XcdBarrier b; b.bar = bar; b.x = xb_xcc_id(); b.st = st;
    if (threadIdx.x == 0) (void)xb_add(&bar[XB_XCNT(b.x)], 1u);
    return b;
}
__device__ __forceinline__ void xcd_barrier_complete(unsigned* bar, unsigned x, unsigned& nloc, unsigned& nx) {
    const unsigned G = gridDim.x * gridDim.y * gridDim.z;
    unsigned sum, cnt, mine, sp = 0u;
    for (;;) {
        sum = 0u; cnt = 0u; mine = 0u;
#pragma unroll
        for (unsigned j = 0; j < 16; ++j) { const unsigned c = xb_ld(&bar[XB_XCNT(j)]); sum += c; cnt += (c > 0u) ? 1u : 0u; mine = (j == x) ? c : mine; }
        if (sum == G) break;
        __builtin_amdgcn_s_sleep(1);
        if ((++sp & 255u) == 0u) { if (xb_ld(&bar[XB_TMO])) break; if (sp > XB_SPIN_CAP) { atomicAdd(&bar[XB_TMO], 1u); break; } }
    }
    nloc = mine > 0u ? mine : 1u; nx = cnt > 0u ? cnt : 1u;
}

__device__ __forceinline__ void xcd_barrier(const XcdBarrier& b) {
    asm volatile("s_waitcnt vmcnt(0)" ::: "memory");
    __syncthreads();
    if (threadIdx.x == 0) {
        unsigned* bar = b.bar;
        __builtin_amdgcn_s_waitcnt(0);
        unsigned nloc = b.st[0], nx = b.st[1];
        if (nloc == 0u) { xcd_barrier_complete(bar, b.x, nloc, nx); b.st[0] = nloc; b.st[1] = nx; }
        const unsigned old = xb_add(&bar[XB_XSUB(b.x)], 1u);
        const unsigned gen = old / nloc;
        if (old + 1u == (gen + 1u) * nloc) {
            __builtin_amdgcn_fence(__ATOMIC_RELEASE, "agent");
            asm volatile("s_waitcnt vmcnt(0)" ::: "memory");
            const unsigned og = xb_add(&bar[XB_TOP], 1u);
            const unsigned tg = og / nx;
            if (og + 1u == (tg + 1u) * nx) xb_add(&bar[XB_TOPGEN], 1u);
            else XB_SPIN(xb_ld(&bar[XB_TOPGEN]) == tg, bar);
            __builtin_amdgcn_fence(__ATOMIC_ACQUIRE, "agent");
            xb_add(&bar[XB_XGEN(b.x)], 1u);
            asm volatile("s_waitcnt vmcnt(0)" ::: "memory");
        } else {
            XB_SPIN(xb_ld(&bar[XB_XGEN(b.x)]) == gen, bar);
            __builtin_amdgcn_fence(__ATOMIC_ACQUIRE, "agent");
            asm volatile("s_waitcnt vmcnt(0)" ::: "memory");
        }
    }
    __syncthreads();
}


__device__ __forceinline__ f32x4 gelu4(const f32x4& u) { f32x4 r;
#pragma unroll
    for (int i = 0; i < 4; ++i) r[i] = 0.5f * u[i] * (1.f + erff(u[i] * 0.70710678118654752f));
    return r; }
__device__ __forceinline__ void d_convgate_v(const Ctx& C, const bf16_t* __restrict__ UG, int row_off, const float* __restrict__ cw, const float* __restrict__ cb, bf16_t* __restrict__ H) {
    constexpr int NFG = DFF / 8, RB = 8, NIT = NFG * ((ML / 2) / RB);
    for (int it = C.gt; it < NIT; it += C.NGT) {
        const int fg = it % NFG, rb = it / NFG, f = fg * 8, uc = (f >> 7) * 256 + (f & 127), lr0 = rb * RB;
        const f32x4 w0a = *(const f32x4*)(cw + f), w0b = *(const f32x4*)(cw + f + 4), w1a = *(const f32x4*)(cw + DFF + f), w1b = *(const f32x4*)(cw + DFF + f + 4);
        const f32x4 w2a = *(const f32x4*)(cw + 2 * DFF + f), w2b = *(const f32x4*)(cw + 2 * DFF + f + 4), ba = *(const f32x4*)(cb + f), bb = *(const f32x4*)(cb + f + 4);
        const int t0 = (row_off + lr0) & (SEQ - 1);
        f32x4 pa = {0.f, 0.f, 0.f, 0.f}, pb = pa, ca, cbv, na, nb;
        if (t0 > 0) unpack8(*(const u32x4*)(UG + (size_t)(lr0 - 1) * 5632 + uc), pa, pb);
        unpack8(*(const u32x4*)(UG + (size_t)lr0 * 5632 + uc), ca, cbv);
#pragma unroll
        for (int r = 0; r < RB; ++r) { const int lr = lr0 + r, t = t0 + r;
            if (t < SEQ - 1) unpack8(*(const u32x4*)(UG + (size_t)(lr + 1) * 5632 + uc), na, nb); else { na = (f32x4){0.f, 0.f, 0.f, 0.f}; nb = na; }
            f32x4 ga, gb; unpack8(*(const u32x4*)(UG + (size_t)lr * 5632 + uc + 128), ga, gb);
            const f32x4 ua = ba + w0a * pa + w1a * ca + w2a * na, ub = bb + w0b * pb + w1b * cbv + w2b * nb;
            *(u32x4*)(H + (size_t)(row_off + lr) * DFF + f) = pack8(gelu4(ua) * ga, gelu4(ub) * gb);
            pa = ca; pb = cbv; ca = na; cbv = nb; }
    }
}

constexpr int LDS_BYTES = 147456;
constexpr int LDS_MISC = 147456 - 64;
struct Params { const float* in[24]; float* out; unsigned char* ws; };
__global__ void __launch_bounds__(512, 2) mega(Params P) {
    extern __shared__ __attribute__((aligned(16))) unsigned char lds[];
    cg::grid_group grid = cg::this_grid();
    { volatile LAS unsigned* m_ = (volatile LAS unsigned*)((LAS unsigned char*)lds + LDS_MISC); if (threadIdx.x < 16) m_[threadIdx.x] = 0u; }
    __syncthreads();
    XcdBarrier bar = xcd_barrier_post((unsigned*)(P.ws + WS_BAR), (volatile LAS unsigned*)((LAS unsigned char*)lds + LDS_MISC));
#define GSYNC() xcd_barrier(bar)
#define CTX() Ctx C; { int t_ = threadIdx.x; asm volatile("" : "+v"(t_)); C.tid = t_; C.lane = C.tid & 63; C.wave = C.tid >> 6; C.bx = blockIdx.x; C.G = gridDim.x; \
    C.gw = C.bx * 8 + C.wave; C.NGW = C.G * 8; C.gt = C.bx * 512 + C.tid; C.NGT = C.G * 512; C.lds = lds; }
    const float* x = P.in[0]; const float* c = P.in[1]; const float* ctx = P.in[2]; const float* cctx = P.in[3];
    const float* lng = P.in[4]; const float* lnb = P.in[5]; const float* wmod = P.in[6]; const float* bmod = P.in[7];
    const float* win = P.in[8]; const float* bgate = P.in[9]; const float* logit = P.in[10]; const float* dlam = P.in[11];
    const float* gsub = P.in[12]; const float* wret = P.in[13]; const float* wdif = P.in[14]; const float* wo = P.in[15];
    const float* ln1g = P.in[16]; const float* ln1b = P.in[17]; const float* wup = P.in[18]; const float* cw = P.in[19];
    const float* cb = P.in[20]; const float* wdn = P.in[21]; const float* ln2g = P.in[22]; const float* ln2b = P.in[23];
    unsigned char* ws = P.ws; float* out = P.out;
    float* MOD = (float*)(ws + WS_MOD); float* TAB = (float*)(ws + WS_TAB); float* SCAL = (float*)(ws + WS_SCAL); float* STATS = (float*)(ws + WS_STATS); float* RS = (float*)(ws + WS_RS);
    bf16_t* WIN = (bf16_t*)(ws + WS_WIN); bf16_t* WRET = (bf16_t*)(ws + WS_WRET); bf16_t* WDIF = (bf16_t*)(ws + WS_WDIF); bf16_t* WO = (bf16_t*)(ws + WS_WO);
    bf16_t* WUP = (bf16_t*)(ws + WS_WUP); bf16_t* WDN = (bf16_t*)(ws + WS_WDN); bf16_t* XM = (bf16_t*)(ws + WS_XM);
    bf16_t* QR = (bf16_t*)(ws + WS_QR); bf16_t* KR = (bf16_t*)(ws + WS_KR); bf16_t* VR = (bf16_t*)(ws + WS_VR); float* SST = (float*)(ws + WS_SST);
    bf16_t* QD = (bf16_t*)(ws + WS_QD); bf16_t* KD = (bf16_t*)(ws + WS_KD); bf16_t* VD = (bf16_t*)(ws + WS_VD); bf16_t* OD = (bf16_t*)(ws + WS_OD); bf16_t* AD = (bf16_t*)(ws + WS_AD);
    bf16_t* SG = (bf16_t*)(ws + WS_SG); float* MR = (float*)(ws + WS_MR); bf16_t* MB = (bf16_t*)(ws + WS_MB);
    bf16_t* UG = (bf16_t*)(ws + WS_UG); bf16_t* H = (bf16_t*)(ws + WS_H);
    bf16_t* YR = (bf16_t*)out;

    {
        CTX();
        float* scr = (float*)(lds + 65536) + C.wave * (64 * 33);
        constexpr int I_IN = 16 * 352, I_RET = 32 * 32, I_DIF = 16 * 32, I_O = 16 * 32, I_UP = 16 * 176, I_DN = 44 * 32;
        constexpr int NIT = I_IN + I_RET + I_DIF + I_O + I_UP + I_DN;
        for (int it = C.gw; it < NIT; it += C.NGW) {
            int r = it;
            if (r < I_IN) { transpose_item<1>(win, 1024, NIN, WIN, scr, r, C.lane); continue; } r -= I_IN;
            if (r < I_RET) { transpose_item<0>(wret, 2048, 1024, WRET, scr, r, C.lane); continue; } r -= I_RET;
            if (r < I_DIF) { transpose_item<0>(wdif, 1024, 1024, WDIF, scr, r, C.lane); continue; } r -= I_DIF;
            if (r < I_O) { transpose_item<0>(wo, 1024, 1024, WO, scr, r, C.lane); continue; } r -= I_O;
            if (r < I_UP) { transpose_item<2>(wup, 1024, 5632, WUP, scr, r, C.lane); continue; } r -= I_UP;
            transpose_item<0>(wdn, 2816, 1024, WDN, scr, r, C.lane);
        }
        d_mod(C, c, cctx, wmod, bmod, MOD);
        d_tables(C, logit, dlam, TAB, SCAL);
    }
    grid.sync();
    { CTX(); d_lnmod(C, x, ctx, lng, lnb, MOD, XM, STATS); }
    GSYNC();
    fast_gemm(lds, XM, WIN + (size_t)C_QR * 1024, MA, 4096, 1024, FEpiRetQKV{QR, KR, VR, TAB});
    GSYNC();
    { CTX(); d_ret_fast(C, QR, KR, VR, YR, SCAL); }
    GSYNC();
    { CTX(); d_ret_stats(C, YR, RS); }
    fast_gemm(lds, XM, WIN + (size_t)C_QD * 1024, MA, 3072, 1024, FEpiDifQKV{QD, KD, VD, TAB});
    GSYNC();
    { CTX(); d_attn_fast(C, QD, KD, VD, AD, SCAL, gsub); }
    GSYNC();
    fast_gemm(lds, XM, WIN + (size_t)C_GR * 1024, ML, 2048, 1024, FEpiGr{YR, RS});
    GSYNC();
    fast_gemm(lds, XM, WIN + (size_t)C_GATE * 1024, ML, 2048, 1024, FEpiGate{SG, bgate});
    GSYNC();
    fast_gemm(lds, YR, WRET, ML, 1024, 2048, FEpiMr{MR, SG});
    GSYNC();
    fast_gemm(lds, AD, WDIF, ML, 1024, 1024, FEpiMb{MB, MR, SG});
    GSYNC();
    fast_gemm(lds, MB, WO, ML, 1024, 1024, FEpiZ1{out, x, STATS, lng, lnb, MOD});
    GSYNC();
    { CTX(); d_ln_rows(C, out, ln1g, ln1b, MOD, XM); }
    GSYNC();
    for (int hf = 0; hf < 2; ++hf) {
        const int r0 = hf * (ML / 2);
        fast_gemm(lds, XM + (size_t)r0 * 1024, WUP, ML / 2, 5632, 1024, FEpiUG{UG});
        GSYNC();
        { CTX(); d_convgate_v(C, UG, r0, cw, cb, H); }
        GSYNC();
    }
    fast_gemm(lds, H, WDN, ML, 1024, DFF, FEpiZ2{out, MOD});
    GSYNC();
    { CTX(); d_ln_rows(C, out, ln2g, ln2b, MOD, (bf16_t*)nullptr); }
}

extern "C" void kernel_launch(void* const* d_in, const int* in_sizes, int n_in, void* d_out, int out_size, void* d_ws, size_t ws_size, hipStream_t stream) {
    static int grid = 0;
    if (grid == 0) {
        if (n_in != 24 || ws_size < WS_NEED) { fprintf(stderr, "kernel_launch: unexpected n_in %d / ws %zu\n", n_in, ws_size); grid = -1; return; }
        int dev = 0, cus = 0, per_cu = 0;
        if (hipGetDevice(&dev) != hipSuccess || hipDeviceGetAttribute(&cus, hipDeviceAttributeMultiprocessorCount, dev) != hipSuccess) { grid = -1; return; }
        if (hipFuncSetAttribute((const void*)mega, hipFuncAttributeMaxDynamicSharedMemorySize, LDS_BYTES) != hipSuccess) { fprintf(stderr, "kernel_launch: hipFuncSetAttribute failed\n"); grid = -1; return; }
        if (hipOccupancyMaxActiveBlocksPerMultiprocessor(&per_cu, (const void*)mega, 512, LDS_BYTES) != hipSuccess || per_cu < 1) { fprintf(stderr, "kernel_launch: occupancy query failed (%d)\n", per_cu); (void)hipGetLastError(); grid = -1; return; }
        grid = cus * 1;
        fprintf(stderr, "kernel_launch: cus %d per_cu %d grid %d\n", cus, per_cu, grid);
    }
    if (grid < 0) return;
    if (hipMemsetAsync((char*)d_ws + WS_BAR, 0, 16384, stream) != hipSuccess) { fprintf(stderr, "kernel_launch: memset failed\n"); return; }
    Params p{};
    for (int i = 0; i < 24; ++i) p.in[i] = (const float*)d_in[i];
    p.out = (float*)d_out; p.ws = (unsigned char*)d_ws;
    void* args[] = {&p};
    hipError_t e = hipLaunchCooperativeKernel((const void*)mega, dim3(grid), dim3(512), args, LDS_BYTES, stream);
    if (e != hipSuccess) fprintf(stderr, "kernel_launch: cooperative launch failed: %s (grid %d)\n", hipGetErrorString(e), grid);
}
```

Before: 3.986 ms.

## Restructure FFN up/gate split, templatize retention passes, hoist RoPE tables, fast GELU

The up-projection GEMM now runs once over all rows and writes U and G into separate buffers, with G stored in place inside H. The conv-gate step then reads them directly, which removes the two-half loop and two grid syncs. The retention stream is split into compile-time forward and backward passes with always-on Q loads and a remapped stream order for a 256-block grid. The RoPE epilogues load each cos/sin table row once per group of rows instead of once per row, and the diff-attention K/V prefetch depth goes up. erf-based GELU is replaced by a polynomial approximation, and a PROBE_DUP macro for per-stage timing duplication is added.

After: 3.781 ms. 1.05x faster.

```diff
diff --git a/kernel.hip b/kernel.hip
--- a/kernel.hip
+++ b/kernel.hip
@@ -43,7 +43,7 @@
 constexpr size_t WS_SG = WS_R;
 constexpr size_t WS_MR = WS_R + 128 * MiB;
 constexpr size_t WS_MB = WS_R + 256 * MiB;
-constexpr size_t WS_UG = WS_R;
+constexpr size_t WS_U = WS_R;
 constexpr size_t WS_H = WS_R + 176 * MiB;
 constexpr size_t WS_NEED = 512 * MiB;
 
@@ -581,14 +581,35 @@
             const bool isq = u.pn < 4; const int h = u.pn & 3;
             if (isq && u.pm >= ML / 256) return;
             bf16_t* dst = (isq ? QR : KR) + h * 256 + j0; const float sc = isq ? 1.f : 0.0625f;
-#pragma unroll
-            EPI_ROWS { const int row = row0 + ai * 128 + m * 16;
-                f32x4 c0 = {1.f, 1.f, 1.f, 1.f}, c1 = c0, s0 = {0.f, 0.f, 0.f, 0.f}, s1 = s0;
-                if (row < ML) { const int t = row & (SEQ - 1), p = (j0 < 64) ? (t >> 6) : (t & 63); const float* tp = TAB + p * 64 + (j0 & 63);
-                    c0 = *(const f32x4*)tp; c1 = *(const f32x4*)(tp + 4); s0 = *(const f32x4*)(tp + 4096); s1 = *(const f32x4*)(tp + 4100); }
-                const f32x4 x1a = acc[ai][0][m][0], x1b = acc[ai][0][m][1], x2a = acc[ai][1][m][0], x2b = acc[ai][1][m][1];
-                const f32x4 o1a = (x1a * c0 - x2a * s0) * sc, o1b = (x1b * c1 - x2b * s1) * sc, o2a = (x2a * c0 + x1a * s0) * sc, o2b = (x2b * c1 + x1b * s1) * sc;
-                bf16_t* rp = dst + (size_t)row * 1024; *(u32x4*)rp = pack8(o1a, o1b); *(u32x4*)(rp + 128) = pack8(o2a, o2b); }
+            const bool lat = u.pm < ML / 256, byrow = j0 < 64;
+#define ROPE_ROW(ai, m) do { const int row = row0 + (ai) * 128 + (m) * 16; \
+                const f32x4 x1a = acc[ai][0][m][0], x1b = acc[ai][0][m][1], x2a = acc[ai][1][m][0], x2b = acc[ai][1][m][1]; \
+                const f32x4 o1a = (x1a * c0 - x2a * s0) * sc, o1b = (x1b * c1 - x2b * s1) * sc, o2a = (x2a * c0 + x1a * s0) * sc, o2b = (x2b * c1 + x1b * s1) * sc; \
+                bf16_t* rp = dst + (size_t)row * 1024; *(u32x4*)rp = pack8(o1a, o1b); *(u32x4*)(rp + PAIRD) = pack8(o2a, o2b); } while (0)
+#define ROPE_TAB(t_) f32x4 c0 = {1.f, 1.f, 1.f, 1.f}, c1 = c0, s0 = {0.f, 0.f, 0.f, 0.f}, s1 = s0; \
+                if (lat) { const int t = (t_) & (SEQ - 1), p = byrow ? (t >> 6) : (t & 63); const float* tp = TBASE + p * TSTR + TOFF; \
+                    c0 = *(const f32x4*)tp; c1 = *(const f32x4*)(tp + 4); s0 = *(const f32x4*)(tp + TSIN); s1 = *(const f32x4*)(tp + TSIN + 4); }
+#define PAIRD 128
+#define TBASE TAB
+#define TSTR 64
+#define TOFF (j0 & 63)
+#define TSIN 4096
+            if (byrow) {
+#pragma unroll
+                for (int ai = 0; ai < 2; ++ai) { ROPE_TAB(row0 + ai * 128)
+#pragma unroll
+                    for (int m = 0; m < 4; ++m) ROPE_ROW(ai, m); }
+            } else {
+#pragma unroll
+                for (int m = 0; m < 4; ++m) { ROPE_TAB(row0 + m * 16)
+#pragma unroll
+                    for (int ai = 0; ai < 2; ++ai) ROPE_ROW(ai, m); }
+            }
+#undef PAIRD
+#undef TBASE
+#undef TSTR
+#undef TOFF
+#undef TSIN
         } else {
             bf16_t* dst = VR + (u.pn - 8) * 256 + j0;
 #pragma unroll
@@ -604,14 +625,28 @@
             if (isq && u.pm >= ML / 256) return;
             const int dd0 = 8 * fq;
             bf16_t* dst = (isq ? QD : KD) + tl * 256 + wc * 64 + dd0; const float sc = isq ? QSCALE : 1.f;
-#pragma unroll
-            EPI_ROWS { const int row = row0 + ai * 128 + m * 16;
-                f32x4 c0 = {1.f, 1.f, 1.f, 1.f}, c1 = c0, s0 = {0.f, 0.f, 0.f, 0.f}, s1 = s0;
-                if (row < ML) { const int t = row & (SEQ - 1), p = (dd0 < 16) ? (t >> 6) : (t & 63); const float* tp = TAB + 8192 + p * 16 + (dd0 & 15);
-                    c0 = *(const f32x4*)tp; c1 = *(const f32x4*)(tp + 4); s0 = *(const f32x4*)(tp + 1024); s1 = *(const f32x4*)(tp + 1028); }
-                const f32x4 x1a = acc[ai][0][m][0], x1b = acc[ai][0][m][1], x2a = acc[ai][1][m][0], x2b = acc[ai][1][m][1];
-                const f32x4 o1a = (x1a * c0 - x2a * s0) * sc, o1b = (x1b * c1 - x2b * s1) * sc, o2a = (x2a * c0 + x1a * s0) * sc, o2b = (x2b * c1 + x1b * s1) * sc;
-                bf16_t* rp = dst + (size_t)row * 1024; *(u32x4*)rp = pack8(o1a, o1b); *(u32x4*)(rp + 32) = pack8(o2a, o2b); }
+            const bool lat = u.pm < ML / 256, byrow = dd0 < 16;
+#define PAIRD 32
+#define TBASE (TAB + 8192)
+#define TSTR 16
+#define TOFF (dd0 & 15)
+#define TSIN 1024
+            if (byrow) {
+#pragma unroll
+                for (int ai = 0; ai < 2; ++ai) { ROPE_TAB(row0 + ai * 128)
+#pragma unroll
+                    for (int m = 0; m < 4; ++m) ROPE_ROW(ai, m); }
+            } else {
+#pragma unroll
+                for (int m = 0; m < 4; ++m) { ROPE_TAB(row0 + m * 16)
+#pragma unroll
+                    for (int ai = 0; ai < 2; ++ai) ROPE_ROW(ai, m); }
+            }
+#undef PAIRD
+#undef TBASE
+#undef TSTR
+#undef TOFF
+#undef TSIN
         } else {
             bf16_t* dst = VD + (u.pn - 8) * 256 + j0;
 #pragma unroll
@@ -673,11 +708,11 @@
                     const f32x4 xv = *(const f32x4*)(x + (size_t)row * 1024 + c); const f32x4 xn = (xv - mu) * rs * gg + bb;
                     *(f32x4*)(Z + (size_t)row * 1024 + c) = xn * ALPHA + gm * acc[ai][bj][m][n]; } }
     } };
-struct FEpiUG { static constexpr bool PERM = true, AFTER_DRAIN = false; bf16_t* UG;
+struct FEpiUG { static constexpr bool PERM = true, AFTER_DRAIN = false; bf16_t* U; bf16_t* G;
     __device__ __forceinline__ void operator()(AccT acc, const pg8::Unit& u, int wr, int wc, int fr, int fq) const {
-        const int row0 = u.pm * 256 + wr * 64 + fr, c0 = u.pn * 256 + wc * 32 + 8 * fq;
-#pragma unroll
-        EPI_ROWS { bf16_t* rp = UG + (size_t)(row0 + ai * 128 + m * 16) * 5632 + c0; *(u32x4*)rp = pack8(acc[ai][0][m][0], acc[ai][0][m][1]); *(u32x4*)(rp + 128) = pack8(acc[ai][1][m][0], acc[ai][1][m][1]); }
+        const int row0 = u.pm * 256 + wr * 64 + fr, c0 = u.pn * 128 + wc * 32 + 8 * fq;
+#pragma unroll
+        EPI_ROWS { const size_t o = (size_t)(row0 + ai * 128 + m * 16) * DFF + c0; *(u32x4*)(U + o) = pack8(acc[ai][0][m][0], acc[ai][0][m][1]); *(u32x4*)(G + o) = pack8(acc[ai][1][m][0], acc[ai][1][m][1]); }
     } };
 struct FEpiZ2 { static constexpr bool PERM = true, AFTER_DRAIN = false; float* Z; const float* MOD;
     __device__ __forceinline__ void operator()(AccT acc, const pg8::Unit& u, int wr, int wc, int fr, int fq) const {
@@ -796,7 +831,7 @@
     const bf16_t* Kc = KD + ((long)ML + b * CTX) * LD + h * 128 + c * 64;
     const bf16_t* Vl = VD + (long)b * SEQ * LD + h * 128;
     const bf16_t* Vc = VD + ((long)ML + b * CTX) * LD + h * 128;
-    constexpr int SDEPTH = 1;
+    constexpr int SDEPTH = 2;
     struct { bf16x8 vs0, vs1, ks; } sr_[SDEPTH];
 #define SLOAD(i, j) do { const long to_ = ((j) < 64) ? (long)(j) * (64 * LD) : (long)((j) - 64) * (64 * LD); const bf16_t* kp_ = ((j) < 64 ? Kl : Kc) + to_; const bf16_t* vp_ = ((j) < 64 ? Vl : Vc) + to_; \
     sr_[i].vs0 = *reinterpret_cast<const bf16x8*>(vp_ + voff); sr_[i].vs1 = *reinterpret_cast<const bf16x8*>(vp_ + voff + 32 * LD); sr_[i].ks = *reinterpret_cast<const bf16x8*>(kp_ + koff); } while (0)
@@ -905,12 +940,9 @@
 __device__ __forceinline__ u32x2 pack4(const f32x4& v) { u32x2 w; w.x = cvtpk(v[0], v[1]); w.y = cvtpk(v[2], v[3]); return w; }
 #define MFMA16(a, b, c) __builtin_amdgcn_mfma_f32_16x16x32_bf16((a), (b), (c), 0, 0, 0)
 
-__device__ __forceinline__ void ret_stream(int b, int h, int vs, const bf16_t* __restrict__ QR, const bf16_t* __restrict__ KR, const bf16_t* __restrict__ VR, bf16_t* __restrict__ YR,
-                                           const float* __restrict__ SCAL, unsigned char* lds_) {
-    int tid_ = threadIdx.x; asm volatile("" : "+v"(tid_));
-    const int tid = tid_, w = __builtin_amdgcn_readfirstlane(tid >> 6), lane = tid & 63, fr = lane & 15, fq = lane >> 4;
-    const lptr lds = (lptr)lds_;
-    const float L2E = 1.4426950408889634f, lgf2 = SCAL[1 + h] * L2E, lgb2 = SCAL[5 + h] * L2E;
+template <int PASS>
+__device__ __forceinline__ void ret_pass(int b, int h, int vs, const bf16_t* __restrict__ QR, const bf16_t* __restrict__ KR, const bf16_t* __restrict__ VR, bf16_t* __restrict__ YR,
+                                         const float lgf2, const float lgb2, const lptr lds, const int tid, const int w, const int fr, const int fq) {
     const int ct = w & 3, it0 = 2 * (w >> 2), jt = w & 3;
     const int qrow = tid >> 5, qch = tid & 31, vrow = tid >> 3, vch = tid & 7;
     const int li4 = (fr >> 2), lip = (fr & 3);
@@ -923,105 +955,120 @@
     const lptr pKt = lds + O_K + (4 * fq + li4) * RSQ + (32 * w + 4 * lip) * 2;
     const lptr pVPt = lds + O_VP + (4 * fq + li4) * RSV + (4 * lip) * 2;
     const lptr pSTw = lds + O_ST + fr * RSQ + (32 * w + 4 * fq) * 2;
+    const float lg2 = PASS ? lgb2 : lgf2, ds = __builtin_amdgcn_exp2f(lg2 * 64.f);
+    const float dkv = __builtin_amdgcn_exp2f(lg2 * (PASS ? (float)vrow : (float)(63 - vrow)));
+    float dq[2], msk[2][4];
+#pragma unroll
+    for (int t = 0; t < 2; ++t) { const int i = 16 * (it0 + t) + fr; dq[t] = __builtin_amdgcn_exp2f(lg2 * (PASS ? (float)(64 - i) : (float)(i + 1)));
+#pragma unroll
+        for (int r = 0; r < 4; ++r) { const int j = 16 * jt + 4 * fq + r, dd = i - j; msk[t][r] = dd > 0 ? __builtin_amdgcn_exp2f(lgf2 * (float)dd) : (dd < 0 ? __builtin_amdgcn_exp2f(lgb2 * (float)(-dd)) : 2.f); } }
+    f32x4 S[2][4];
+#pragma unroll
+    for (int dt = 0; dt < 2; ++dt)
+#pragma unroll
+        for (int c4 = 0; c4 < 4; ++c4) S[dt][c4] = (f32x4){0.f, 0.f, 0.f, 0.f};
+    bf16x8 stq[4], stk[4], stv;
+#define RT_ROWBASE(step, rb, rq, lat) do { if ((step) < 4) { const int cc_ = PASS ? 3 - (step) : (step); rb = ML + b * CTX + cc_ * 64; rq = b * SEQ; lat = false; } \
+        else { const int n_ = PASS ? (NSTEP - 1) - (step) : (step) - 4; rb = b * SEQ + n_ * 64; rq = rb; lat = true; } } while (0)
+#define RT_LOAD(step) do { int rb_, rq_; bool lat_; RT_ROWBASE(step, rb_, rq_, lat_); (void)lat_; \
+        _Pragma("unroll") for (int k = 0; k < 4; ++k) { stk[k] = *(const bf16x8*)(KR + (size_t)(rb_ + qrow + 16 * k) * 1024 + h * 256 + qch * 8); \
+            stq[k] = *(const bf16x8*)(QR + (size_t)(rq_ + qrow + 16 * k) * 1024 + h * 256 + qch * 8); } \
+        stv = *(const bf16x8*)(VR + (size_t)(rb_ + vrow) * 2048 + h * 512 + vs * 64 + vch * 8); } while (0)
+#define RT_WRITE() do { \
+        _Pragma("unroll") for (int k = 0; k < 4; ++k) { *(__attribute__((address_space(3))) bf16x8*)(lds + O_K + (qrow + 16 * k) * RSQ + qch * 16) = stk[k]; \
+            *(__attribute__((address_space(3))) bf16x8*)(lds + O_Q + (qrow + 16 * k) * RSQ + qch * 16) = stq[k]; } \
+        *(__attribute__((address_space(3))) bf16x8*)(lds + O_V + vrow * RSV + vch * 16) = stv; \
+        { f32x4 a_, b_; unpack8(__builtin_bit_cast(u32x4, stv), a_, b_); a_ = a_ * dkv; b_ = b_ * dkv; const u32x4 w_ = pack8(a_, b_); \
+          *(__attribute__((address_space(3))) u32x4*)(lds + O_VP + vrow * RSV + vch * 16) = w_; } } while (0)
+    RT_LOAD(0); RT_WRITE();
 #pragma unroll 1
-    for (int pass = 0; pass < 2; ++pass) {
-        const float lg2 = pass ? lgb2 : lgf2, ds = __builtin_amdgcn_exp2f(lg2 * 64.f);
-        const float dkv = __builtin_amdgcn_exp2f(lg2 * (pass ? (float)vrow : (float)(63 - vrow)));
-        float dq[2], msk[2][4];
-#pragma unroll
-        for (int t = 0; t < 2; ++t) { const int i = 16 * (it0 + t) + fr; dq[t] = __builtin_amdgcn_exp2f(lg2 * (pass ? (float)(64 - i) : (float)(i + 1)));
-#pragma unroll
-            for (int r = 0; r < 4; ++r) { const int j = 16 * jt + 4 * fq + r, dd = i - j; msk[t][r] = dd > 0 ? __builtin_amdgcn_exp2f(lgf2 * (float)dd) : (dd < 0 ? __builtin_amdgcn_exp2f(lgb2 * (float)(-dd)) : 2.f); } }
-        f32x4 S[2][4];
+    for (int step = 0; step < NSTEP; ++step) {
+        int rowbase, rq_unused; bool lat; RT_ROWBASE(step, rowbase, rq_unused, lat); (void)rq_unused;
+        __syncthreads();
+        bf16_t* yp0 = YR + (size_t)(rowbase + 16 * it0 + fr) * 2048 + h * 512 + vs * 64 + 16 * ct + 4 * fq; bf16_t* yp1 = yp0 + (size_t)16 * 2048;
+        u32x2 yo0 = {0u, 0u}, yo1 = {0u, 0u};
+        if (PASS == 1 && lat) { yo0 = *(const u32x2*)yp0; yo1 = *(const u32x2*)yp1; }
+        { const int nx = step + 1 < NSTEP ? step + 1 : step; RT_LOAD(nx); }
+        if (lat) {
+            f32x4 ay0 = {0.f, 0.f, 0.f, 0.f}, ay1 = ay0, ap0 = ay0, ap1 = ay0;
+            bf16x8 as_c = ld128(pS), q0_c = ld128(pQ0), q1_c = ld128(pQ1), ak_c = q0_c;
+            if (PASS == 0) ak_c = ld128(pK);
+#pragma unroll
+            for (int ks = 0; ks < 8; ++ks) {
+                bf16x8 as_n = as_c, q0_n = q0_c, q1_n = q1_c, ak_n = ak_c;
+                if (ks < 7) { as_n = ld128(pS + 64 * (ks + 1)); q0_n = ld128(pQ0 + 64 * (ks + 1)); q1_n = ld128(pQ1 + 64 * (ks + 1)); if (PASS == 0) ak_n = ld128(pK + 64 * (ks + 1)); }
+                ay0 = MFMA16(as_c, q0_c, ay0); ay1 = MFMA16(as_c, q1_c, ay1);
+                if (PASS == 0) { ap0 = MFMA16(ak_c, q0_c, ap0); ap1 = MFMA16(ak_c, q1_c, ap1); }
+                as_c = as_n; q0_c = q0_n; q1_c = q1_n; ak_c = ak_n;
+            }
+            ay0 = ay0 * dq[0]; ay1 = ay1 * dq[1];
+            if (PASS == 0) {
+#pragma unroll
+                for (int r = 0; r < 4; ++r) { ap0[r] *= msk[0][r]; ap1[r] *= msk[1][r]; }
+                *(__attribute__((address_space(3))) u32x2*)(pPw) = pack4(ap0); *(__attribute__((address_space(3))) u32x2*)(pPw + 16 * RSV) = pack4(ap1);
+                __syncthreads();
+                const bf16x8 av0 = trfrag(pVt, pVt + 16 * RSV), av1 = trfrag(pVt + 32 * RSV, pVt + 32 * RSV + 16 * RSV);
+                u32x2 pl[2][2], ph[2][2];
+#pragma unroll
+                for (int ks = 0; ks < 2; ++ks)
+#pragma unroll
+                    for (int t = 0; t < 2; ++t) { pl[ks][t] = *(const __attribute__((address_space(3))) u32x2*)(pPr + t * 16 * RSV + ks * 64); ph[ks][t] = *(const __attribute__((address_space(3))) u32x2*)(pPr + t * 16 * RSV + ks * 64 + 32); }
+#pragma unroll
+                for (int ks = 0; ks < 2; ++ks) { const u32x4 b0 = {pl[ks][0].x, pl[ks][0].y, ph[ks][0].x, ph[ks][0].y}, b1 = {pl[ks][1].x, pl[ks][1].y, ph[ks][1].x, ph[ks][1].y};
+                    ay0 = MFMA16(ks ? av1 : av0, __builtin_bit_cast(bf16x8, b0), ay0); ay1 = MFMA16(ks ? av1 : av0, __builtin_bit_cast(bf16x8, b1), ay1); }
+                *(u32x2*)yp0 = pack4(ay0); *(u32x2*)yp1 = pack4(ay1);
+            } else {
+                f32x4 o0, o1;
+                o0[0] = __uint_as_float(yo0.x << 16); o0[1] = __uint_as_float(yo0.x & 0xffff0000u); o0[2] = __uint_as_float(yo0.y << 16); o0[3] = __uint_as_float(yo0.y & 0xffff0000u);
+                o1[0] = __uint_as_float(yo1.x << 16); o1[1] = __uint_as_float(yo1.x & 0xffff0000u); o1[2] = __uint_as_float(yo1.y << 16); o1[3] = __uint_as_float(yo1.y & 0xffff0000u);
+                *(u32x2*)yp0 = pack4(ay0 + o0); *(u32x2*)yp1 = pack4(ay1 + o1);
+            }
+        }
+        bf16x8 ak[2][2], bv[2][4];
+#pragma unroll
+        for (int ks = 0; ks < 2; ++ks) {
+#pragma unroll
+            for (int dt = 0; dt < 2; ++dt) ak[ks][dt] = trfrag(pKt + dt * 32 + ks * 32 * RSQ, pKt + dt * 32 + ks * 32 * RSQ + 16 * RSQ);
+#pragma unroll
+            for (int c4 = 0; c4 < 4; ++c4) bv[ks][c4] = trfrag(pVPt + c4 * 32 + ks * 32 * RSV, pVPt + c4 * 32 + ks * 32 * RSV + 16 * RSV);
+        }
 #pragma unroll
         for (int dt = 0; dt < 2; ++dt)
 #pragma unroll
-            for (int c4 = 0; c4 < 4; ++c4) S[dt][c4] = (f32x4){0.f, 0.f, 0.f, 0.f};
-        bf16x8 stq[4], stk[4], stv;
-#define RT_ROWBASE(step, rb, lat) do { if ((step) < 4) { const int cc_ = pass ? 3 - (step) : (step); rb = ML + b * CTX + cc_ * 64; lat = false; } \
-            else { const int n_ = pass ? (NSTEP - 1) - (step) : (step) - 4; rb = b * SEQ + n_ * 64; lat = true; } } while (0)
-#define RT_LOAD(step) do { int rb_; bool lat_; RT_ROWBASE(step, rb_, lat_); \
-            _Pragma("unroll") for (int k = 0; k < 4; ++k) { stk[k] = *(const bf16x8*)(KR + (size_t)(rb_ + qrow + 16 * k) * 1024 + h * 256 + qch * 8); \
-                if (lat_) stq[k] = *(const bf16x8*)(QR + (size_t)(rb_ + qrow + 16 * k) * 1024 + h * 256 + qch * 8); } \
-            stv = *(const bf16x8*)(VR + (size_t)(rb_ + vrow) * 2048 + h * 512 + vs * 64 + vch * 8); } while (0)
-#define RT_WRITE(step) do { int rb_; bool lat_; RT_ROWBASE(step, rb_, lat_); (void)rb_; \
-            _Pragma("unroll") for (int k = 0; k < 4; ++k) { *(__attribute__((address_space(3))) bf16x8*)(lds + O_K + (qrow + 16 * k) * RSQ + qch * 16) = stk[k]; \
-                if (lat_) *(__attribute__((address_space(3))) bf16x8*)(lds + O_Q + (qrow + 16 * k) * RSQ + qch * 16) = stq[k]; } \
-            *(__attribute__((address_space(3))) bf16x8*)(lds + O_V + vrow * RSV + vch * 16) = stv; \
-            { f32x4 a_, b_; unpack8(__builtin_bit_cast(u32x4, stv), a_, b_); a_ = a_ * dkv; b_ = b_ * dkv; const u32x4 w_ = pack8(a_, b_); \
-              *(__attribute__((address_space(3))) u32x4*)(lds + O_VP + vrow * RSV + vch * 16) = w_; } } while (0)
-        RT_LOAD(0); RT_WRITE(0);
-#pragma unroll 1
-        for (int step = 0; step < NSTEP; ++step) {
-            int rowbase; bool lat; RT_ROWBASE(step, rowbase, lat);
-            __syncthreads();
-            if (step + 1 < NSTEP) RT_LOAD(step + 1);
-            if (lat) {
-                bf16_t* yp0 = YR + (size_t)(rowbase + 16 * it0 + fr) * 2048 + h * 512 + vs * 64 + 16 * ct + 4 * fq; bf16_t* yp1 = yp0 + (size_t)16 * 2048;
-                u32x2 yo0 = {0u, 0u}, yo1 = {0u, 0u};
-                if (pass) { yo0 = *(const u32x2*)yp0; yo1 = *(const u32x2*)yp1; }
-                f32x4 ay0 = {0.f, 0.f, 0.f, 0.f}, ay1 = ay0, ap0 = ay0, ap1 = ay0;
-#pragma unroll
-                for (int ks = 0; ks < 8; ++ks) {
-                    const bf16x8 as = ld128(pS + 64 * ks), q0 = ld128(pQ0 + 64 * ks), q1 = ld128(pQ1 + 64 * ks);
-                    ay0 = MFMA16(as, q0, ay0); ay1 = MFMA16(as, q1, ay1);
-                    if (pass == 0) { const bf16x8 ak = ld128(pK + 64 * ks); ap0 = MFMA16(ak, q0, ap0); ap1 = MFMA16(ak, q1, ap1); }
-                }
-                ay0 = ay0 * dq[0]; ay1 = ay1 * dq[1];
-                if (pass == 0) {
-#pragma unroll
-                    for (int r = 0; r < 4; ++r) { ap0[r] *= msk[0][r]; ap1[r] *= msk[1][r]; }
-                    *(__attribute__((address_space(3))) u32x2*)(pPw) = pack4(ap0); *(__attribute__((address_space(3))) u32x2*)(pPw + 16 * RSV) = pack4(ap1);
-                    __syncthreads();
-#pragma unroll
-                    for (int ks = 0; ks < 2; ++ks) {
-                        const bf16x8 av = trfrag(pVt + ks * 32 * RSV, pVt + ks * 32 * RSV + 16 * RSV);
-                        const u32x2 l0 = *(const __attribute__((address_space(3))) u32x2*)(pPr + ks * 64), h0 = *(const __attribute__((address_space(3))) u32x2*)(pPr + ks * 64 + 32);
-                        const u32x2 l1 = *(const __attribute__((address_space(3))) u32x2*)(pPr + 16 * RSV + ks * 64), h1 = *(const __attribute__((address_space(3))) u32x2*)(pPr + 16 * RSV + ks * 64 + 32);
-                        const u32x4 b0 = {l0.x, l0.y, h0.x, h0.y}, b1 = {l1.x, l1.y, h1.x, h1.y};
-                        ay0 = MFMA16(av, __builtin_bit_cast(bf16x8, b0), ay0); ay1 = MFMA16(av, __builtin_bit_cast(bf16x8, b1), ay1);
-                    }
-                    *(u32x2*)yp0 = pack4(ay0); *(u32x2*)yp1 = pack4(ay1);
-                } else {
-                    f32x4 o0, o1;
-                    o0[0] = __uint_as_float(yo0.x << 16); o0[1] = __uint_as_float(yo0.x & 0xffff0000u); o0[2] = __uint_as_float(yo0.y << 16); o0[3] = __uint_as_float(yo0.y & 0xffff0000u);
-                    o1[0] = __uint_as_float(yo1.x << 16); o1[1] = __uint_as_float(yo1.x & 0xffff0000u); o1[2] = __uint_as_float(yo1.y << 16); o1[3] = __uint_as_float(yo1.y & 0xffff0000u);
-                    *(u32x2*)yp0 = pack4(ay0 + o0); *(u32x2*)yp1 = pack4(ay1 + o1);
-                }
-            }
+            for (int c4 = 0; c4 < 4; ++c4) S[dt][c4] = S[dt][c4] * ds;
+#pragma unroll
+        for (int ks = 0; ks < 2; ++ks)
 #pragma unroll
             for (int dt = 0; dt < 2; ++dt)
 #pragma unroll
-                for (int c4 = 0; c4 < 4; ++c4) S[dt][c4] = S[dt][c4] * ds;
-#pragma unroll
-            for (int ks = 0; ks < 2; ++ks) {
-                bf16x8 ak[2], bv[4];
-#pragma unroll
-                for (int dt = 0; dt < 2; ++dt) ak[dt] = trfrag(pKt + dt * 32 + ks * 32 * RSQ, pKt + dt * 32 + ks * 32 * RSQ + 16 * RSQ);
-#pragma unroll
-                for (int c4 = 0; c4 < 4; ++c4) bv[c4] = trfrag(pVPt + c4 * 32 + ks * 32 * RSV, pVPt + c4 * 32 + ks * 32 * RSV + 16 * RSV);
-#pragma unroll
-                for (int dt = 0; dt < 2; ++dt)
-#pragma unroll
-                    for (int c4 = 0; c4 < 4; ++c4) S[dt][c4] = MFMA16(ak[dt], bv[c4], S[dt][c4]);
-            }
-            __syncthreads();
-#pragma unroll
-            for (int dt = 0; dt < 2; ++dt)
-#pragma unroll
-                for (int c4 = 0; c4 < 4; ++c4) *(__attribute__((address_space(3))) u32x2*)(pSTw + c4 * 16 * RSQ + dt * 32) = pack4(S[dt][c4]);
-            if (step + 1 < NSTEP) RT_WRITE(step + 1);
-        }
+                for (int c4 = 0; c4 < 4; ++c4) S[dt][c4] = MFMA16(ak[ks][dt], bv[ks][c4], S[dt][c4]);
         __syncthreads();
+#pragma unroll
+        for (int dt = 0; dt < 2; ++dt)
+#pragma unroll
+            for (int c4 = 0; c4 < 4; ++c4) *(__attribute__((address_space(3))) u32x2*)(pSTw + c4 * 16 * RSQ + dt * 32) = pack4(S[dt][c4]);
+        RT_WRITE();
+    }
+    __syncthreads();
 #undef RT_ROWBASE
 #undef RT_LOAD
 #undef RT_WRITE
-    }
+}
+__device__ __forceinline__ void ret_stream(int b, int h, int vs, const bf16_t* __restrict__ QR, const bf16_t* __restrict__ KR, const bf16_t* __restrict__ VR, bf16_t* __restrict__ YR,
+                                           const float* __restrict__ SCAL, unsigned char* lds_) {
+    int tid_ = threadIdx.x; asm volatile("" : "+v"(tid_));
+    const int tid = tid_, w = __builtin_amdgcn_readfirstlane(tid >> 6), lane = tid & 63, fr = lane & 15, fq = lane >> 4;
+    const float L2E = 1.4426950408889634f, lgf2 = SCAL[1 + h] * L2E, lgb2 = SCAL[5 + h] * L2E;
+    ret_pass<0>(b, h, vs, QR, KR, VR, YR, lgf2, lgb2, (lptr)lds_, tid, w, fr, fq);
+    ret_pass<1>(b, h, vs, QR, KR, VR, YR, lgf2, lgb2, (lptr)lds_, tid, w, fr, fq);
 }
 #undef MFMA16
 }
 __device__ __forceinline__ void d_ret_fast(const Ctx& C, const bf16_t* __restrict__ QR, const bf16_t* __restrict__ KR, const bf16_t* __restrict__ VR, bf16_t* __restrict__ YR, const float* __restrict__ SCAL) {
-    for (int sid = C.bx; sid < 256; sid += C.G) rt::ret_stream(sid >> 5, (sid >> 3) & 3, sid & 7, QR, KR, VR, YR, SCAL, C.lds);
+    for (int sid0 = C.bx; sid0 < 256; sid0 += C.G) {
+        const int sid = (C.G == 256) ? ((sid0 & 7) * 32 + (sid0 >> 3)) : sid0;
+        rt::ret_stream(sid >> 5, (sid >> 3) & 3, sid & 7, QR, KR, VR, YR, SCAL, C.lds);
+    }
 }
 
 
@@ -1096,30 +1143,39 @@
 }
 
 
+__device__ __forceinline__ float gelu1(float v) {
+    const float av = fabsf(v), t = __builtin_amdgcn_rcpf(av * 0.2316418882f + 1.0f);
+    float q = t * 0.5307027145f + (-0.7265760135f); q = q * t + 0.7107068705f; q = q * t + (-0.142248368f); q = q * t + 0.127414796f; q = q * t;
+    const float e = __builtin_amdgcn_exp2f((v * v) * (-0.72134752044f)), m = v * (q * e);
+    return v < 0.f ? m : v - m; }
 __device__ __forceinline__ f32x4 gelu4(const f32x4& u) { f32x4 r;
 #pragma unroll
-    for (int i = 0; i < 4; ++i) r[i] = 0.5f * u[i] * (1.f + erff(u[i] * 0.70710678118654752f));
+    for (int i = 0; i < 4; ++i) r[i] = gelu1(u[i]);
     return r; }
-__device__ __forceinline__ void d_convgate_v(const Ctx& C, const bf16_t* __restrict__ UG, int row_off, const float* __restrict__ cw, const float* __restrict__ cb, bf16_t* __restrict__ H) {
-    constexpr int NFG = DFF / 8, RB = 8, NIT = NFG * ((ML / 2) / RB);
+__device__ __forceinline__ void d_convgate_v(const Ctx& C, const bf16_t* __restrict__ U, const float* __restrict__ cw, const float* __restrict__ cb, bf16_t* H) {
+    constexpr int NFG = DFF / 8, RB = 8, NIT = NFG * (ML / RB);
     for (int it = C.gt; it < NIT; it += C.NGT) {
-        const int fg = it % NFG, rb = it / NFG, f = fg * 8, uc = (f >> 7) * 256 + (f & 127), lr0 = rb * RB;
+        const int fg = it % NFG, rb = it / NFG, f = fg * 8, r0 = rb * RB;
         const f32x4 w0a = *(const f32x4*)(cw + f), w0b = *(const f32x4*)(cw + f + 4), w1a = *(const f32x4*)(cw + DFF + f), w1b = *(const f32x4*)(cw + DFF + f + 4);
         const f32x4 w2a = *(const f32x4*)(cw + 2 * DFF + f), w2b = *(const f32x4*)(cw + 2 * DFF + f + 4), ba = *(const f32x4*)(cb + f), bb = *(const f32x4*)(cb + f + 4);
-        const int t0 = (row_off + lr0) & (SEQ - 1);
+        const int t0 = r0 & (SEQ - 1);
         f32x4 pa = {0.f, 0.f, 0.f, 0.f}, pb = pa, ca, cbv, na, nb;
-        if (t0 > 0) unpack8(*(const u32x4*)(UG + (size_t)(lr0 - 1) * 5632 + uc), pa, pb);
-        unpack8(*(const u32x4*)(UG + (size_t)lr0 * 5632 + uc), ca, cbv);
-#pragma unroll
-        for (int r = 0; r < RB; ++r) { const int lr = lr0 + r, t = t0 + r;
-            if (t < SEQ - 1) unpack8(*(const u32x4*)(UG + (size_t)(lr + 1) * 5632 + uc), na, nb); else { na = (f32x4){0.f, 0.f, 0.f, 0.f}; nb = na; }
-            f32x4 ga, gb; unpack8(*(const u32x4*)(UG + (size_t)lr * 5632 + uc + 128), ga, gb);
+        if (t0 > 0) unpack8(*(const u32x4*)(U + (size_t)(r0 - 1) * DFF + f), pa, pb);
+        unpack8(*(const u32x4*)(U + (size_t)r0 * DFF + f), ca, cbv);
+#pragma unroll
+        for (int r = 0; r < RB; ++r) { const int row = r0 + r, t = t0 + r;
+            if (t < SEQ - 1) unpack8(*(const u32x4*)(U + (size_t)(row + 1) * DFF + f), na, nb); else { na = (f32x4){0.f, 0.f, 0.f, 0.f}; nb = na; }
+            f32x4 ga, gb; unpack8(*(const u32x4*)(H + (size_t)row * DFF + f), ga, gb);
             const f32x4 ua = ba + w0a * pa + w1a * ca + w2a * na, ub = bb + w0b * pb + w1b * cbv + w2b * nb;
-            *(u32x4*)(H + (size_t)(row_off + lr) * DFF + f) = pack8(gelu4(ua) * ga, gelu4(ub) * gb);
+            *(u32x4*)(H + (size_t)row * DFF + f) = pack8(gelu4(ua) * ga, gelu4(ub) * gb);
             pa = ca; pb = cbv; ca = na; cbv = nb; }
     }
 }
 
+#ifndef PROBE_DUP
+#define PROBE_DUP -1
+#endif
+#define REP(k) for (int rep_ = 0; rep_ < ((PROBE_DUP == (k)) ? 2 : 1); ++rep_)
 constexpr int LDS_BYTES = 147456;
 constexpr int LDS_MISC = 147456 - 64;
 struct Params { const float* in[24]; float* out; unsigned char* ws; };
@@ -1145,7 +1201,7 @@
     bf16_t* QR = (bf16_t*)(ws + WS_QR); bf16_t* KR = (bf16_t*)(ws + WS_KR); bf16_t* VR = (bf16_t*)(ws + WS_VR); float* SST = (float*)(ws + WS_SST);
     bf16_t* QD = (bf16_t*)(ws + WS_QD); bf16_t* KD = (bf16_t*)(ws + WS_KD); bf16_t* VD = (bf16_t*)(ws + WS_VD); bf16_t* OD = (bf16_t*)(ws + WS_OD); bf16_t* AD = (bf16_t*)(ws + WS_AD);
     bf16_t* SG = (bf16_t*)(ws + WS_SG); float* MR = (float*)(ws + WS_MR); bf16_t* MB = (bf16_t*)(ws + WS_MB);
-    bf16_t* UG = (bf16_t*)(ws + WS_UG); bf16_t* H = (bf16_t*)(ws + WS_H);
+    bf16_t* UB = (bf16_t*)(ws + WS_U); bf16_t* H = (bf16_t*)(ws + WS_H);
     bf16_t* YR = (bf16_t*)out;
 
     {
@@ -1166,36 +1222,33 @@
         d_tables(C, logit, dlam, TAB, SCAL);
     }
     grid.sync();
-    { CTX(); d_lnmod(C, x, ctx, lng, lnb, MOD, XM, STATS); }
-    GSYNC();
-    fast_gemm(lds, XM, WIN + (size_t)C_QR * 1024, MA, 4096, 1024, FEpiRetQKV{QR, KR, VR, TAB});
-    GSYNC();
-    { CTX(); d_ret_fast(C, QR, KR, VR, YR, SCAL); }
-    GSYNC();
-    { CTX(); d_ret_stats(C, YR, RS); }
-    fast_gemm(lds, XM, WIN + (size_t)C_QD * 1024, MA, 3072, 1024, FEpiDifQKV{QD, KD, VD, TAB});
-    GSYNC();
-    { CTX(); d_attn_fast(C, QD, KD, VD, AD, SCAL, gsub); }
+    REP(1) { CTX(); d_lnmod(C, x, ctx, lng, lnb, MOD, XM, STATS); }
+    GSYNC();
+    REP(2) fast_gemm(lds, XM, WIN + (size_t)C_QR * 1024, MA, 4096, 1024, FEpiRetQKV{QR, KR, VR, TAB});
+    GSYNC();
+    REP(3) { CTX(); d_ret_fast(C, QR, KR, VR, YR, SCAL); }
+    GSYNC();
+    REP(11) { CTX(); d_ret_stats(C, YR, RS); }
+    REP(4) fast_gemm(lds, XM, WIN + (size_t)C_QD * 1024, MA, 3072, 1024, FEpiDifQKV{QD, KD, VD, TAB});
+    GSYNC();
+    REP(5) { CTX(); d_attn_fast(C, QD, KD, VD, AD, SCAL, gsub); }
     GSYNC();
     fast_gemm(lds, XM, WIN + (size_t)C_GR * 1024, ML, 2048, 1024, FEpiGr{YR, RS});
     GSYNC();
-    fast_gemm(lds, XM, WIN + (size_t)C_GATE * 1024, ML, 2048, 1024, FEpiGate{SG, bgate});
-    GSYNC();
-    fast_gemm(lds, YR, WRET, ML, 1024, 2048, FEpiMr{MR, SG});
-    GSYNC();
-    fast_gemm(lds, AD, WDIF, ML, 1024, 1024, FEpiMb{MB, MR, SG});
+    REP(6) fast_gemm(lds, XM, WIN + (size_t)C_GATE * 1024, ML, 2048, 1024, FEpiGate{SG, bgate});
+    GSYNC();
+    REP(7) fast_gemm(lds, YR, WRET, ML, 1024, 2048, FEpiMr{MR, SG});
+    GSYNC();
+    REP(8) fast_gemm(lds, AD, WDIF, ML, 1024, 1024, FEpiMb{MB, MR, SG});
     GSYNC();
     fast_gemm(lds, MB, WO, ML, 1024, 1024, FEpiZ1{out, x, STATS, lng, lnb, MOD});
     GSYNC();
     { CTX(); d_ln_rows(C, out, ln1g, ln1b, MOD, XM); }
     GSYNC();
-    for (int hf = 0; hf < 2; ++hf) {
-        const int r0 = hf * (ML / 2);
-        fast_gemm(lds, XM + (size_t)r0 * 1024, WUP, ML / 2, 5632, 1024, FEpiUG{UG});
-        GSYNC();
-        { CTX(); d_convgate_v(C, UG, r0, cw, cb, H); }
-        GSYNC();
-    }
+    REP(9) fast_gemm(lds, XM, WUP, ML, 5632, 1024, FEpiUG{UB, H});
+    GSYNC();
+    { CTX(); d_convgate_v(C, UB, cw, cb, H); }
+    GSYNC();
     fast_gemm(lds, H, WDN, ML, 1024, DFF, FEpiZ2{out, MOD});
     GSYNC();
     { CTX(); d_ln_rows(C, out, ln2g, ln2b, MOD, (bf16_t*)nullptr); }
```
